# Optimization experiments

Measured on AMD Instinct MI355X. Metric: run time of the kernel, lower is better.

Reference implementation:

```python
"""Two layers of a bidirectional hybrid encoder trunk with parallel head groups.

Each layer (sandwich RMSNorm around every sub-layer):
  1. token mixing: one combined input projection feeds three parallel head groups
     (A differential attention, B LongNet-style dilated sliding-window attention,
     C multi-head latent attention). Their outputs are concatenated and passed
     through one output projection.
  2. cross-attention (4 heads) into 256 memory tokens.
  3. dense SwiGLU FFN.
Inputs:  x (BATCH, SEQ, D_MODEL) f32, mem (BATCH, 256, D_MODEL) f32,
         positions (BATCH, SEQ) int32, plus per-layer parameters stacked on a DEPTH axis.
Output:  (BATCH, SEQ, D_MODEL).
"""
import math
import jax, jax.numpy as jnp
from jax import lax
import numpy as np


D_MODEL = 1024
BATCH = 16
SEQ = 2048
DEPTH = 2

HEAD_DIM = 64
ROPE_THETA = 500000.0
ROT_DIM = HEAD_DIM // 4
NORM_EPS = 1e-6
Q_BLOCK = 128
NEG_INF = -1e30
N_NORMS = 7

A_HEADS = 4
A_QK_DIM = 64
A_V_DIM = 2 * A_QK_DIM
B_HEADS = 4
B_PATTERNS = ((128, 1), (512, 4), (2048, 16))
C_HEADS = 4
C_Q_RANK = 256
C_KV_RANK = 128
C_NOPE_DIM = 64
C_ROPE_DIM = 32
C_V_DIM = 64
MEM_LEN = 256
MEM_HEADS = 4
MEM_HEAD_DIM = 64
D_FF = -(-(8 * D_MODEL) // (3 * 256)) * 256

A_WIDTH = A_HEADS * A_V_DIM
B_WIDTH = B_HEADS * HEAD_DIM
C_WIDTH = C_HEADS * C_V_DIM
D_MIX = A_WIDTH + B_WIDTH + C_WIDTH
IN_SPLITS = (A_HEADS * 2 * A_QK_DIM, A_HEADS * 2 * A_QK_DIM, A_WIDTH,
             B_WIDTH, B_WIDTH, B_WIDTH, C_Q_RANK, C_KV_RANK, C_ROPE_DIM)
D_IN = sum(IN_SPLITS)


def rmsnorm(x, g):
    xf = x.astype(jnp.float32)
    y = xf * lax.rsqrt(jnp.mean(xf * xf, axis=-1, keepdims=True) + NORM_EPS)
    return (y * g.astype(jnp.float32)).astype(x.dtype)


def rope_tables(positions, dim):
    inv = ROPE_THETA ** (-jnp.arange(0, dim, 2, dtype=jnp.float32) / dim)
    ang = positions.astype(jnp.float32)[..., None] * inv
    return jnp.cos(ang), jnp.sin(ang)


def apply_rope(x, cos, sin):
    half = cos.shape[-1]
    shape = cos.shape[:2] + (1,) * (x.ndim - 3) + (half,)
    c = cos.reshape(shape).astype(x.dtype)
    s = sin.reshape(shape).astype(x.dtype)
    x1, x2 = x[..., :half], x[..., half:]
    return jnp.concatenate([x1 * c - x2 * s, x2 * c + x1 * s], axis=-1)


def partial_rope(x, cos, sin):
    rd = 2 * cos.shape[-1]
    return jnp.concatenate([apply_rope(x[..., :rd], cos, sin), x[..., rd:]], axis=-1)


def diff_attention(q, k, v, lam, subln_g, lam_init):
    B, S, H = q.shape[:3]
    nb = S // Q_BLOCK
    kh = k.transpose(0, 2, 3, 1, 4)
    vh = v.transpose(0, 2, 1, 3)
    qb = q.transpose(0, 2, 3, 1, 4).reshape(B, H, 2, nb, Q_BLOCK, A_QK_DIM)
    qb = qb.transpose(3, 0, 1, 2, 4, 5)
    scale = A_QK_DIM ** -0.5

    def block(q_blk):
        s = jnp.einsum('bhmqd,bhmkd->bhmqk', q_blk, kh).astype(jnp.float32) * scale
        p = jax.nn.softmax(s, axis=-1)
        w = p[:, :, 0] - lam * p[:, :, 1]
        return jnp.einsum('bhqk,bhkd->bhqd', w.astype(vh.dtype), vh)

    o = lax.map(block, qb)
    o = o.transpose(1, 0, 3, 2, 4).reshape(B, S, H, A_V_DIM)
    o = rmsnorm(o, subln_g) * (1.0 - lam_init)
    return o.reshape(B, S, H * A_V_DIM)


def dilated_branch(q, k, v, window, dilation):
    B, S, H, E = q.shape
    half = window // (2 * dilation)
    blk = half
    L = S // dilation
    Lp = -(-L // blk) * blk
    nb = Lp // blk

    def sub(t):
        return t.reshape(B, L, dilation, H, E).transpose(0, 2, 3, 1, 4)

    qs, ks, vs = sub(q), sub(k), sub(v)
    qb = jnp.pad(qs, ((0, 0), (0, 0), (0, 0), (0, Lp - L), (0, 0))).reshape(B, dilation, H, nb, blk, E)
    pad_kv = ((0, 0), (0, 0), (0, 0), (blk, Lp - L + blk), (0, 0))

    def band(t):
        tp = jnp.pad(t, pad_kv).reshape(B, dilation, H, nb + 2, blk, E)
        return jnp.concatenate([tp[:, :, :, 0:nb], tp[:, :, :, 1:nb + 1], tp[:, :, :, 2:nb + 2]], axis=4)

    kw, vw = band(ks), band(vs)
    jq = np.arange(nb)[:, None, None] * blk + np.arange(blk)[None, :, None]
    jk = (np.arange(nb)[:, None, None] - 1) * blk + np.arange(3 * blk)[None, None, :]
    valid = (np.abs(jq - jk) <= half) & (jk >= 0) & (jk < L)
    s = jnp.einsum('bdhnqe,bdhnke->bdhnqk', qb, kw).astype(jnp.float32) * (E ** -0.5)
    s = jnp.where(valid, s, NEG_INF)
    m = jnp.max(s, axis=-1, keepdims=True)
    e = jnp.exp(s - m)
    den = jnp.sum(e, axis=-1)
    o = jnp.einsum('bdhnqk,bdhnke->bdhnqe', e, vw.astype(jnp.float32)) / den[..., None]
    lse = m[..., 0] + jnp.log(den)
    o = o.reshape(B, dilation, H, Lp, E)[:, :, :, :L].transpose(0, 3, 1, 2, 4).reshape(B, S, H, E)
    lse = lse.reshape(B, dilation, H, Lp)[:, :, :, :L].transpose(0, 3, 1, 2).reshape(B, S, H)
    return o, lse


def dilated_attention(q, k, v):
    B, S, H, E = q.shape
    outs, lses = [], []
    for window, dilation in B_PATTERNS:
        o, lse = dilated_branch(q, k, v, window, dilation)
        outs.append(o)
        lses.append(lse)
    alpha = jax.nn.softmax(jnp.stack(lses, axis=0), axis=0)
    out = jnp.sum(alpha[..., None] * jnp.stack(outs, axis=0), axis=0)
    return out.astype(q.dtype).reshape(B, S, H * E)


def latent_attention(c_q, c_kv, k_rope, q_norm_g, kv_norm_g, w_q_up, w_kv_up, cos_c, sin_c):
    B, S, _ = c_q.shape
    nb = S // Q_BLOCK
    q = (rmsnorm(c_q, q_norm_g) @ w_q_up).reshape(B, S, C_HEADS, C_NOPE_DIM + C_ROPE_DIM)
    q_nope = q[..., :C_NOPE_DIM]
    q_rope = apply_rope(q[..., C_NOPE_DIM:], cos_c, sin_c)
    kv = (rmsnorm(c_kv, kv_norm_g) @ w_kv_up).reshape(B, S, C_HEADS, C_NOPE_DIM + C_V_DIM)
    kn = kv[..., :C_NOPE_DIM].transpose(0, 2, 1, 3)
    vh = kv[..., C_NOPE_DIM:].transpose(0, 2, 1, 3)
    kr = apply_rope(k_rope, cos_c, sin_c)
    qn = q_nope.transpose(0, 2, 1, 3).reshape(B, C_HEADS, nb, Q_BLOCK, C_NOPE_DIM).transpose(2, 0, 1, 3, 4)
    qr = q_rope.transpose(0, 2, 1, 3).reshape(B, C_HEADS, nb, Q_BLOCK, C_ROPE_DIM).transpose(2, 0, 1, 3, 4)
    scale = (C_NOPE_DIM + C_ROPE_DIM) ** -0.5

    def block(args):
        qn_b, qr_b = args
        s = (jnp.einsum('bhqd,bhkd->bhqk', qn_b, kn)
             + jnp.einsum('bhqr,bkr->bhqk', qr_b, kr)).astype(jnp.float32) * scale
        p = jax.nn.softmax(s, axis=-1)
        return jnp.einsum('bhqk,bhkd->bhqd', p.astype(vh.dtype), vh)

    o = lax.map(block, (qn, qr))
    return o.transpose(1, 0, 3, 2, 4).reshape(B, S, C_HEADS * C_V_DIM)


def memory_attention(h, mem_n, w_q, w_kv, w_o):
    B, S, _ = h.shape
    M = mem_n.shape[1]
    q = (h @ w_q).reshape(B, S, MEM_HEADS, MEM_HEAD_DIM)
    kv = (mem_n @ w_kv).reshape(B, M, 2, MEM_HEADS, MEM_HEAD_DIM)
    k, v = kv[:, :, 0], kv[:, :, 1]
    s = jnp.einsum('bqhd,bkhd->bhqk', q, k).astype(jnp.float32) * (MEM_HEAD_DIM ** -0.5)
    p = jax.nn.softmax(s, axis=-1)
    o = jnp.einsum('bhqk,bkhd->bqhd', p.astype(v.dtype), v).reshape(B, S, MEM_HEADS * MEM_HEAD_DIM)
    return o @ w_o


def setup_inputs(seed: int = 0) -> dict:
    key = jax.random.key(seed)
    ks = jax.random.split(key, 20)
    f32 = jnp.float32

    def nrm(k, shape, fan_in):
        return jax.random.normal(k, shape, f32) * (fan_in ** -0.5)

    def gain(k, shape):
        return 1.0 + 0.05 * jax.random.normal(k, shape, f32)

    x = jax.random.normal(ks[0], (BATCH, SEQ, D_MODEL), f32)
    mem = jax.random.normal(ks[1], (BATCH, MEM_LEN, D_MODEL), f32)
    offsets = jax.random.randint(ks[2], (BATCH, 1), 0, 4096, dtype=jnp.int32)
    positions = (offsets + jnp.arange(SEQ, dtype=jnp.int32)[None, :]).astype(jnp.int32)
    return {
        'x': x,
        'mem': mem,
        'positions': positions,
        'norm_gains': gain(ks[3], (DEPTH, N_NORMS, D_MODEL)),
        'w_in': nrm(ks[4], (DEPTH, D_MODEL, D_IN), D_MODEL),
        'w_out': nrm(ks[5], (DEPTH, D_MIX, D_MODEL), D_MIX),
        'diff_lambda': 0.1 * jax.random.normal(ks[6], (DEPTH, 4, A_QK_DIM), f32),
        'diff_subln': gain(ks[7], (DEPTH, A_V_DIM)),
        'mla_q_norm': gain(ks[8], (DEPTH, C_Q_RANK)),
        'mla_kv_norm': gain(ks[9], (DEPTH, C_KV_RANK)),
        'w_mla_q_up': nrm(ks[10], (DEPTH, C_Q_RANK, C_HEADS * (C_NOPE_DIM + C_ROPE_DIM)), C_Q_RANK),
        'w_mla_kv_up': nrm(ks[11], (DEPTH, C_KV_RANK, C_HEADS * (C_NOPE_DIM + C_V_DIM)), C_KV_RANK),
        'w_mem_q': nrm(ks[12], (DEPTH, D_MODEL, MEM_HEADS * MEM_HEAD_DIM), D_MODEL),
        'w_mem_kv': nrm(ks[13], (DEPTH, D_MODEL, 2 * MEM_HEADS * MEM_HEAD_DIM), D_MODEL),
        'w_mem_o': nrm(ks[14], (DEPTH, MEM_HEADS * MEM_HEAD_DIM, D_MODEL), MEM_HEADS * MEM_HEAD_DIM),
        'w_ffn_gate': nrm(ks[15], (DEPTH, D_MODEL, D_FF), D_MODEL),
        'w_ffn_up': nrm(ks[16], (DEPTH, D_MODEL, D_FF), D_MODEL),
        'w_ffn_down': nrm(ks[17], (DEPTH, D_FF, D_MODEL), D_FF),
    }


def reference(x, mem, positions, norm_gains, w_in, w_out, diff_lambda, diff_subln,
              mla_q_norm, mla_kv_norm, w_mla_q_up, w_mla_kv_up, w_mem_q, w_mem_kv,
              w_mem_o, w_ffn_gate, w_ffn_up, w_ffn_down):
    B, S, _ = x.shape
    cos_p, sin_p = rope_tables(positions, ROT_DIM)
    cos_c, sin_c = rope_tables(positions, C_ROPE_DIM)
    split_points = np.cumsum(IN_SPLITS)[:-1].tolist()
    for l in range(DEPTH):
        g = norm_gains[l]
        h = rmsnorm(x, g[0])
        qa, ka, va, qb, kb, vb, cq, ckv, kr = jnp.split(h @ w_in[l], split_points, axis=-1)
        lam_init = 0.8 - 0.6 * math.exp(-0.3 * l)
        lv = diff_lambda[l].astype(jnp.float32)
        lam = jnp.exp(jnp.sum(lv[0] * lv[1])) - jnp.exp(jnp.sum(lv[2] * lv[3])) + lam_init
        qa = partial_rope(qa.reshape(B, S, A_HEADS, 2, A_QK_DIM), cos_p, sin_p)
        ka = partial_rope(ka.reshape(B, S, A_HEADS, 2, A_QK_DIM), cos_p, sin_p)
        oa = diff_attention(qa, ka, va.reshape(B, S, A_HEADS, A_V_DIM), lam, diff_subln[l], lam_init)
        qb = partial_rope(qb.reshape(B, S, B_HEADS, HEAD_DIM), cos_p, sin_p)
        kb = partial_rope(kb.reshape(B, S, B_HEADS, HEAD_DIM), cos_p, sin_p)
        ob = dilated_attention(qb, kb, vb.reshape(B, S, B_HEADS, HEAD_DIM))
        oc = latent_attention(cq, ckv, kr, mla_q_norm[l], mla_kv_norm[l],
                              w_mla_q_up[l], w_mla_kv_up[l], cos_c, sin_c)
        mixed = jnp.concatenate([oa, ob, oc], axis=-1) @ w_out[l]
        x = x + rmsnorm(mixed, g[1])
        h = rmsnorm(x, g[2])
        mem_n = rmsnorm(mem, g[3])
        x = x + rmsnorm(memory_attention(h, mem_n, w_mem_q[l], w_mem_kv[l], w_mem_o[l]), g[4])
        h = rmsnorm(x, g[5])
        f = (jax.nn.silu(h @ w_ffn_gate[l]) * (h @ w_ffn_up[l])) @ w_ffn_down[l]
        x = x + rmsnorm(f, g[6])
    return x
```

## Files before the change

### kernel.hip

```cpp
#include <hip/hip_runtime.h>
#include <hip/hip_cooperative_groups.h>
#include <cstdio>
#include <cstdint>
namespace cg = cooperative_groups;

#define LAS __attribute__((address_space(3)))
constexpr int NWAVES = 8;
constexpr int LDS_BYTES = 147456;
constexpr int BATCH = 16, SEQ = 2048, DM = 1024, MTOK = BATCH * SEQ, DEPTH = 2;
constexpr int DIN = 2720, QKV_LD = 2816, DFF = 2816, MEML = 256, MEMTOK = BATCH * MEML;
constexpr float NORM_EPS = 1e-6f;
constexpr float LOG2E = 1.4426950408889634f;

#define XB_TMO      128
#define XB_XCNT(j)  (256  + 64 * (j))
#define XB_XSUB(j)  (1280 + 64 * (j))
#define XB_XGEN(j)  (2304 + 64 * (j))
#define XB_TOP      3328
#define XB_TOPGEN   3392
#define XCD_BAR_WORDS 3456
#define XB_SPIN_CAP (1u << 18)
__device__ __forceinline__ unsigned xb_ld(unsigned* p)              { return __hip_atomic_load(p, __ATOMIC_RELAXED, __HIP_MEMORY_SCOPE_AGENT); }
__device__ __forceinline__ unsigned xb_add(unsigned* p, unsigned v) { return __hip_atomic_fetch_add(p, v, __ATOMIC_RELAXED, __HIP_MEMORY_SCOPE_AGENT); }
__device__ __forceinline__ unsigned xb_xcc_id() { return (unsigned)__builtin_amdgcn_s_getreg((3 << 11) | 20) & 0xFu; }
#define XB_SPIN(cond, bar) do { unsigned _sp = 0; while (cond) { __builtin_amdgcn_s_sleep(1); \
    if ((++_sp & 255u) == 0u) { if (xb_ld(&(bar)[XB_TMO])) break; if (_sp > XB_SPIN_CAP) { atomicAdd(&(bar)[XB_TMO], 1u); break; } } } } while (0)
struct XcdBarrier { unsigned* bar; unsigned x; volatile LAS unsigned* st; };
__device__ __forceinline__ XcdBarrier xcd_barrier_post(unsigned* bar, volatile LAS unsigned* st) {
    XcdBarrier b; b.bar = bar; b.x = xb_xcc_id(); b.st = st;
    if (threadIdx.x == 0) (void)xb_add(&bar[XB_XCNT(b.x)], 1u);
    return b;
}
__device__ __forceinline__ void xcd_barrier_complete(unsigned* bar, unsigned x, unsigned& nloc, unsigned& nx) {
    const unsigned G = gridDim.x * gridDim.y * gridDim.z;
    unsigned sum, cnt, mine, sp = 0u;
    for (;;) {
        sum = 0u; cnt = 0u; mine = 0u;
#pragma unroll
        for (unsigned j = 0; j < 16; ++j) { const unsigned c = xb_ld(&bar[XB_XCNT(j)]); sum += c; cnt += (c > 0u) ? 1u : 0u; mine = (j == x) ? c : mine; }
        if (sum == G) break;
        __builtin_amdgcn_s_sleep(1);
        if ((++sp & 255u) == 0u) { if (xb_ld(&bar[XB_TMO])) break; if (sp > XB_SPIN_CAP) { atomicAdd(&bar[XB_TMO], 1u); break; } }
    }
    nloc = mine > 0u ? mine : 1u; nx = cnt > 0u ? cnt : 1u;
}
__device__ __forceinline__ void xcd_barrier(const XcdBarrier& b) {
    asm volatile("s_waitcnt vmcnt(0)" ::: "memory");
    __syncthreads();
    if (threadIdx.x == 0) {
        unsigned* bar = b.bar;
        __builtin_amdgcn_s_waitcnt(0);
        unsigned nloc = b.st[0], nx = b.st[1];
        if (nloc == 0u) { xcd_barrier_complete(bar, b.x, nloc, nx); b.st[0] = nloc; b.st[1] = nx; }
        const unsigned old = xb_add(&bar[XB_XSUB(b.x)], 1u);
        const unsigned gen = old / nloc;
        if (old + 1u == (gen + 1u) * nloc) {
            __builtin_amdgcn_fence(__ATOMIC_RELEASE, "agent");
            asm volatile("s_waitcnt vmcnt(0)" ::: "memory");
            const unsigned og = xb_add(&bar[XB_TOP], 1u);
            const unsigned tg = og / nx;
            if (og + 1u == (tg + 1u) * nx) xb_add(&bar[XB_TOPGEN], 1u);
            else XB_SPIN(xb_ld(&bar[XB_TOPGEN]) == tg, bar);
            __builtin_amdgcn_fence(__ATOMIC_ACQUIRE, "agent");
            xb_add(&bar[XB_XGEN(b.x)], 1u);
            asm volatile("s_waitcnt vmcnt(0)" ::: "memory");
        } else {
            XB_SPIN(xb_ld(&bar[XB_XGEN(b.x)]) == gen, bar);
            __builtin_amdgcn_fence(__ATOMIC_ACQUIRE, "agent");
            asm volatile("s_waitcnt vmcnt(0)" ::: "memory");
        }
    }
    __syncthreads();
}

namespace pg8 {
#define PG8_LAS __attribute__((address_space(3)))
typedef unsigned short bf16_t;
typedef short bf16x8 __attribute__((ext_vector_type(8)));
typedef float f32x4 __attribute__((ext_vector_type(4)));
typedef unsigned u32x4 __attribute__((ext_vector_type(4)));
constexpr int BM = 256, BK = 64, HALF = 128, HTB = HALF * BK * 2  , STAGE_BYTES = 8 * HTB, NXCD = 8, WGM = 8;

__host__ __device__ __forceinline__ int lds_byte(int r, int c) { const int st = (r >> 4) * 2 + (c >> 5), rr = r & 15, cc = c & 31, ob = rr * 64 + cc * 2; return st * 1024 + (ob ^ (((ob >> 9) & 1) << 5)); }
__host__ __device__ __forceinline__ void stage_rc(int b, int& R, int& C) { const int st = b / 1024, sb = b % 1024, swz = sb ^ (((sb >> 9) & 1) << 5); R = (st >> 1) * 16 + swz / 64; C = (st & 1) * 32 + (swz % 64) / 2; }
__host__ __device__ __forceinline__ int perm32(int rho) { const int n = rho >> 4, i = rho & 15; return 8 * (i >> 2) + 4 * n + (i & 3); }

struct Unit { int pm, pn; };
struct Gemm { const bf16_t* A; const bf16_t* Bt; int M, N, K, lda; };

struct StaticOrder {
    int nM, nN, nwg, G, c;
    __host__ __device__ void init(int M, int N, int G_, int c_) { nM = M / BM; nN = N / BM; nwg = nM * nN; G = G_; c = c_; }
    __host__ __device__ bool next(int i, Unit& u) const {
        const long L = (long)i * G + c; if (L >= nwg) return false;
        int wgid = (int)L; { const int q = nwg / NXCD, r = nwg % NXCD, xcd = wgid % NXCD, off = wgid / NXCD; wgid = (xcd < r ? xcd * (q + 1) : r * (q + 1) + (xcd - r) * q) + off; }
        const int nig = WGM * nN, gid = wgid / nig, fm = gid * WGM, gsz = (nM - fm) < WGM ? (nM - fm) : WGM;
        u.pm = fm + ((wgid % nig) % gsz); u.pn = (wgid % nig) / gsz; return true;
    }
    __device__ __forceinline__ void a_ready(const Unit&) const {}
    __device__ __forceinline__ void done(const Unit&) const {}
};

template <class Epi, class Sched, bool ALIGN_EPI = false, bool SP2 = false>
__device__ __forceinline__ void gemm_phase(PG8_LAS unsigned char* lds, const Gemm g, const Sched& S, const Epi& E) {
    int tid_ = threadIdx.x; asm volatile("" : "+v"(tid_));
    const int tid = tid_, wid = __builtin_amdgcn_readfirstlane(tid >> 6), lane = tid & 63, wr = wid >> 2, wc = wid & 3, fr = lane & 15, fq = lane >> 4;
    const int K = g.K, nt = K / BK;
    unsigned voffA[2], voffB[2];
#pragma unroll
    for (int i = 0; i < 2; ++i) { int R, C; stage_rc(tid * 16 + i * 8192, R, C); const int Rb = Epi::PERM ? ((R & ~31) + perm32(R & 31)) : R;
        voffA[i] = (unsigned)(R * g.lda + C) * 2u; voffB[i] = (unsigned)(Rb * K + C) * 2u; }
    const size_t kstep = (size_t)(BK * 2);
    const size_t hstepA = (size_t)HALF * g.lda * 2, hstepB = (size_t)HALF * K * 2;
    const size_t tstepA = 2 * hstepA, tstepB = 2 * hstepB;
    const unsigned ldsw = (unsigned)wid * 1024u;
    const int aoff = lds_byte(wr * 64 + fr, fq * 8), boff = lds_byte(wc * 32 + fr, fq * 8);
#define PG8_SA(b, h) (((b) * 2 + (h)) * HTB)
#define PG8_SB(b, h) ((4 + (b) * 2 + (h)) * HTB)
#define PG8_STAGE(bufoff, gbase, voff) do { _Pragma("unroll") for (int _i = 0; _i < 2; ++_i) \
        __builtin_amdgcn_global_load_lds((const unsigned*)((const char*)(gbase) + (voff)[_i]), (PG8_LAS unsigned*)(lds + (bufoff) + ldsw + _i * 8192), 16, 0, 0); } while (0)
#define PG8_LDA(dst, b, h) do { _Pragma("unroll") for (int m = 0; m < 4; ++m) _Pragma("unroll") for (int k = 0; k < 2; ++k) dst[m][k] = *(const PG8_LAS bf16x8*)(lds + PG8_SA(b, h) + aoff + m * 2048 + k * 1024); } while (0)
#define PG8_LDB(dst, b, h) do { _Pragma("unroll") for (int n = 0; n < 2; ++n) _Pragma("unroll") for (int k = 0; k < 2; ++k) dst[n][k] = *(const PG8_LAS bf16x8*)(lds + PG8_SB(b, h) + boff + n * 2048 + k * 1024); } while (0)
#define PG8_MMA(ai, bj, At, Bt) do { __builtin_amdgcn_s_setprio(1); _Pragma("unroll") for (int m = 0; m < 4; ++m) _Pragma("unroll") for (int n = 0; n < 2; ++n) _Pragma("unroll") for (int k = 0; k < 2; ++k) \
        acc[ai][bj][m][n] = __builtin_amdgcn_mfma_f32_16x16x32_bf16(Bt[n][k], At[m][k], acc[ai][bj][m][n], 0, 0, 0); __builtin_amdgcn_s_setprio(0); } while (0)
#define PG8_WAIT_V(n) asm volatile("s_waitcnt vmcnt(" #n ")" ::: "memory")
#define PG8_WAIT_L(n) asm volatile("s_waitcnt lgkmcnt(" #n ")" ::: "memory")
#define PG8_BAR __builtin_amdgcn_s_barrier()
#define PG8_SCHED __builtin_amdgcn_sched_barrier(0)
    Unit cur, nxt; int ui = 0;
    if (!S.next(0, cur)) return;
    f32x4 acc[2][2][4][2];
#pragma unroll
    for (int a = 0; a < 2; ++a)
#pragma unroll
        for (int b = 0; b < 2; ++b)
#pragma unroll
            for (int m = 0; m < 4; ++m)
#pragma unroll
                for (int n = 0; n < 2; ++n) acc[a][b][m][n] = (f32x4){0.f, 0.f, 0.f, 0.f};
    bf16x8 At[4][2], B0[2][2], B1[2][2];
    const char* cA = (const char*)g.A + (size_t)cur.pm * tstepA; const char* cB = (const char*)g.Bt + (size_t)cur.pn * tstepB;
    S.a_ready(cur);
    if constexpr (SP2) {
        PG8_STAGE(PG8_SB(0, 0), cB, voffB); PG8_STAGE(PG8_SB(0, 1), cB + hstepB, voffB); PG8_STAGE(PG8_SA(0, 0), cA, voffA); PG8_STAGE(PG8_SA(0, 1), cA + hstepA, voffA);
        if (wr == 1) PG8_BAR;
        PG8_WAIT_V(2); PG8_BAR;
        PG8_STAGE(PG8_SB(1, 0), cB + kstep, voffB); PG8_STAGE(PG8_SA(1, 0), cA + kstep, voffA); PG8_STAGE(PG8_SB(1, 1), cB + hstepB + kstep, voffB);
        PG8_WAIT_V(6); PG8_BAR;
    } else {
        PG8_STAGE(PG8_SB(0, 0), cB, voffB); PG8_STAGE(PG8_SA(0, 0), cA, voffA); PG8_STAGE(PG8_SB(0, 1), cB + hstepB, voffB); PG8_STAGE(PG8_SA(0, 1), cA + hstepA, voffA);
        if (wr == 1) PG8_BAR;
        PG8_WAIT_V(4); PG8_BAR;
        PG8_STAGE(PG8_SB(1, 0), cB + kstep, voffB); PG8_STAGE(PG8_SA(1, 0), cA + kstep, voffA); PG8_STAGE(PG8_SB(1, 1), cB + hstepB + kstep, voffB);
        PG8_WAIT_V(6); PG8_BAR;
    }
    for (;;) {
        const bool has_next = S.next(ui + 1, nxt);
        const char* nA = has_next ? (const char*)g.A + (size_t)nxt.pm * tstepA : cA; const char* nB = has_next ? (const char*)g.Bt + (size_t)nxt.pn * tstepB : cB;
        for (int t = 0; t < nt; t += 2) {
            const bool last = (t == nt - 2);
            const char* a1 = cA + (size_t)(t + 1) * kstep;
            const char* a2 = last ? nA : cA + (size_t)(t + 2) * kstep; const char* b2 = last ? nB : cB + (size_t)(t + 2) * kstep;
            const char* a3 = a2 + kstep; const char* b3 = b2 + kstep;
            if (last && has_next) S.a_ready(nxt);
            if constexpr (SP2) {
            PG8_LDB(B0, 0, 0); PG8_LDB(B1, 0, 1); PG8_SCHED; PG8_LDA(At, 0, 0); PG8_STAGE(PG8_SA(1, 1), a1 + hstepA, voffA);
            PG8_WAIT_V(8); PG8_WAIT_L(0); PG8_BAR; PG8_MMA(0, 0, At, B0); PG8_MMA(0, 1, At, B1); PG8_BAR; PG8_SCHED;
            PG8_LDA(At, 0, 1); PG8_STAGE(PG8_SB(0, 0), b2, voffB); PG8_STAGE(PG8_SB(0, 1), b2 + hstepB, voffB); PG8_STAGE(PG8_SA(0, 0), a2, voffA);
            PG8_WAIT_V(8); PG8_WAIT_L(0); PG8_BAR; PG8_MMA(1, 0, At, B0); PG8_MMA(1, 1, At, B1); PG8_BAR; PG8_SCHED;
            PG8_LDB(B0, 1, 0); PG8_LDB(B1, 1, 1); PG8_SCHED; PG8_LDA(At, 1, 0); PG8_STAGE(PG8_SA(0, 1), a2 + hstepA, voffA);
            PG8_WAIT_V(8); PG8_WAIT_L(0); PG8_BAR; PG8_MMA(0, 0, At, B0); PG8_MMA(0, 1, At, B1); PG8_BAR; PG8_SCHED;
            PG8_LDA(At, 1, 1); PG8_STAGE(PG8_SB(1, 0), b3, voffB); PG8_STAGE(PG8_SB(1, 1), b3 + hstepB, voffB); PG8_STAGE(PG8_SA(1, 0), a3, voffA);
            PG8_WAIT_V(8); PG8_WAIT_L(0); PG8_BAR; PG8_MMA(1, 0, At, B0); PG8_MMA(1, 1, At, B1); PG8_BAR; PG8_SCHED;
            } else {
            PG8_LDB(B0, 0, 0); PG8_SCHED; PG8_LDA(At, 0, 0); PG8_STAGE(PG8_SA(1, 1), a1 + hstepA, voffA);
            PG8_WAIT_L(8); PG8_BAR; PG8_WAIT_L(0); PG8_MMA(0, 0, At, B0); PG8_BAR; PG8_SCHED;
            PG8_LDB(B1, 0, 1); PG8_STAGE(PG8_SB(0, 0), b2, voffB);
            PG8_BAR; PG8_WAIT_L(0); PG8_MMA(0, 1, At, B1); PG8_BAR;
            PG8_LDA(At, 0, 1); PG8_STAGE(PG8_SA(0, 0), a2, voffA);
            PG8_BAR; PG8_WAIT_L(0); PG8_MMA(1, 0, At, B0); PG8_BAR; PG8_SCHED;
            PG8_STAGE(PG8_SB(0, 1), b2 + hstepB, voffB);
            PG8_WAIT_V(6); PG8_BAR; PG8_MMA(1, 1, At, B1); PG8_BAR;
            PG8_LDB(B0, 1, 0); PG8_SCHED; PG8_LDA(At, 1, 0); PG8_STAGE(PG8_SA(0, 1), a2 + hstepA, voffA);
            PG8_WAIT_L(8); PG8_BAR; PG8_WAIT_L(0); PG8_MMA(0, 0, At, B0); PG8_BAR; PG8_SCHED;
            PG8_LDB(B1, 1, 1); PG8_STAGE(PG8_SB(1, 0), b3, voffB);
            PG8_BAR; PG8_WAIT_L(0); PG8_MMA(0, 1, At, B1); PG8_BAR;
            PG8_LDA(At, 1, 1); PG8_STAGE(PG8_SA(1, 0), a3, voffA);
            PG8_BAR; PG8_WAIT_L(0); PG8_MMA(1, 0, At, B0); PG8_BAR; PG8_SCHED;
            PG8_STAGE(PG8_SB(1, 1), b3 + hstepB, voffB);
            PG8_WAIT_V(6); PG8_BAR; PG8_MMA(1, 1, At, B1); PG8_BAR;
            }
        }
        if constexpr (ALIGN_EPI) { if (wr == 0) PG8_BAR; }
        if constexpr (!Epi::AFTER_DRAIN) { E(acc, cur, wr, wc, fr, fq); S.done(cur); }
        if (!has_next) break;
#pragma unroll
        for (int a = 0; a < 2; ++a)
#pragma unroll
            for (int b = 0; b < 2; ++b)
#pragma unroll
                for (int m = 0; m < 4; ++m)
#pragma unroll
                    for (int n = 0; n < 2; ++n) acc[a][b][m][n] = (f32x4){0.f, 0.f, 0.f, 0.f};
        cur = nxt; cA = nA; cB = nB; ++ui;
        if constexpr (ALIGN_EPI) { if (wr == 1) PG8_BAR; }
    }
    PG8_WAIT_V(0);
    if constexpr (!ALIGN_EPI) { if (wr == 0) PG8_BAR; }
    PG8_BAR;
    if constexpr (Epi::AFTER_DRAIN) { E.fused(acc, cur, wr, wc, fr, fq, lds, wid, lane); S.done(cur); }
#undef PG8_SA
#undef PG8_SB
#undef PG8_STAGE
#undef PG8_LDA
#undef PG8_LDB
#undef PG8_MMA
#undef PG8_WAIT_V
#undef PG8_WAIT_L
#undef PG8_BAR
#undef PG8_SCHED
}
}

namespace pg8 {
__device__ __forceinline__ unsigned cvt_pk_bf16(float lo, float hi) { unsigned r; asm volatile("v_cvt_pk_bf16_f32 %0, %1, %2" : "=v"(r) : "v"(lo), "v"(hi)); return r; }
__device__ __forceinline__ void store8(bf16_t* p, const f32x4 v0, const f32x4 v1) {
    u32x4 w; w.x = cvt_pk_bf16(v0[0], v0[1]); w.y = cvt_pk_bf16(v0[2], v0[3]); w.z = cvt_pk_bf16(v1[0], v1[1]); w.w = cvt_pk_bf16(v1[2], v1[3]);
    *(u32x4*)p = w;
}
__device__ __forceinline__ void rot4(f32x4& a, f32x4& b, const f32x4 c, const f32x4 s) {
    const f32x4 x1 = a, x2 = b; a = x1 * c - x2 * s; b = x2 * c + x1 * s;
}
struct EpiPlain {
    static constexpr bool PERM = true, AFTER_DRAIN = false;
    bf16_t* O; int ldc; const float* rs;
    __device__ __forceinline__ void operator()(const f32x4 (&acc)[2][2][4][2], const Unit& u, int wr, int wc, int fr, int fq) const {
        const int row0 = u.pm * BM + wr * 64 + fr, col0 = u.pn * BM + wc * 32 + 8 * fq;
#pragma unroll
        for (int ai = 0; ai < 2; ++ai)
#pragma unroll
            for (int m = 0; m < 4; ++m) { const int row = row0 + ai * HALF + m * 16; bf16_t* rowp = O + (size_t)row * ldc + col0;
                const float sc = rs ? rs[row] : 1.0f;
#pragma unroll
                for (int bj = 0; bj < 2; ++bj) store8(rowp + bj * HALF, acc[ai][bj][m][0] * sc, acc[ai][bj][m][1] * sc);
                asm volatile("" ::: "memory"); }
    }
};
struct EpiQKV {
    static constexpr bool PERM = true, AFTER_DRAIN = false;
    bf16_t* O; const float* ropeP; const float* ropeC; float* cqssq; float* ckvssq; const float* rs;
    __device__ __forceinline__ void operator()(const f32x4 (&acc)[2][2][4][2], const Unit& u, int wr, int wc, int fr, int fq) const {
        const int pn = u.pn;
        const int row0 = u.pm * BM + wr * 64 + fr, col0 = pn * BM + wc * 32 + 8 * fq;
        const bool rope64 = ((pn < 4) || pn == 6 || pn == 7) && !(wc & 1) && (fq < 2);
        const bool ropekr = (pn == 10) && (wc == 0);
#pragma unroll
        for (int ai = 0; ai < 2; ++ai)
#pragma unroll
            for (int m = 0; m < 4; ++m) {
                const int row = row0 + ai * HALF + m * 16;
                f32x4 v[2][2];
#pragma unroll
                for (int bj = 0; bj < 2; ++bj) { v[bj][0] = acc[ai][bj][m][0] * rs[row]; v[bj][1] = acc[ai][bj][m][1] * rs[row]; }
                if (rope64) {
                    const f32x4 c = *(const f32x4*)(ropeP + (size_t)row * 16 + fq * 4), s = *(const f32x4*)(ropeP + (size_t)row * 16 + 8 + fq * 4);
                    rot4(v[0][0], v[0][1], c, s); rot4(v[1][0], v[1][1], c, s);
                }
                if (ropekr) {
                    const f32x4 c = *(const f32x4*)(ropeC + (size_t)row * 32 + fq * 4), s = *(const f32x4*)(ropeC + (size_t)row * 32 + 16 + fq * 4);
                    rot4(v[1][0], v[1][1], c, s);
                }
                if (pn == 9 || pn == 10) {
                    float ss = 0.f;
#pragma unroll
                    for (int e = 0; e < 4; ++e) ss += v[0][0][e] * v[0][0][e] + v[0][1][e] * v[0][1][e];
                    if (pn == 9) {
#pragma unroll
                        for (int e = 0; e < 4; ++e) ss += v[1][0][e] * v[1][0][e] + v[1][1][e] * v[1][1][e];
                    }
                    ss += __shfl_xor(ss, 16); ss += __shfl_xor(ss, 32);
                    if (fq == 0) { float* dst = (pn == 9) ? cqssq : ckvssq; dst[(size_t)row * 4 + wc] = ss; }
                }
                bf16_t* rowp = O + (size_t)row * QKV_LD + col0;
                store8(rowp, v[0][0], v[0][1]); store8(rowp + HALF, v[1][0], v[1][1]);
                asm volatile("" ::: "memory");
            }
    }
};
template <bool ROPE, int NCOLS> struct EpiMLA {
    static constexpr bool PERM = true, AFTER_DRAIN = false;
    bf16_t* O; const float* ssq; const float* ropeC;
    __device__ __forceinline__ void operator()(const f32x4 (&acc)[2][2][4][2], const Unit& u, int wr, int wc, int fr, int fq) const {
        const int row0 = u.pm * BM + wr * 64 + fr, col0 = u.pn * BM + wc * 32 + 8 * fq;
#pragma unroll
        for (int ai = 0; ai < 2; ++ai)
#pragma unroll
            for (int m = 0; m < 4; ++m) {
                const int row = row0 + ai * HALF + m * 16;
                const f32x4 p = *(const f32x4*)(ssq + (size_t)row * 4);
                const float rstd = __builtin_amdgcn_rsqf(((p[0] + p[1]) + (p[2] + p[3])) * (1.0f / NCOLS) + NORM_EPS);
#pragma unroll
                for (int bj = 0; bj < 2; ++bj) {
                    const int c0 = col0 + bj * HALF;
                    f32x4 v0 = acc[ai][bj][m][0] * rstd, v1 = acc[ai][bj][m][1] * rstd;
                    if (ROPE) { const int w = c0 % 96;
                        if (c0 < 384 && w >= 64) { const int f = (w - 64) >> 3;
                            const f32x4 c = *(const f32x4*)(ropeC + (size_t)row * 32 + f * 4), s = *(const f32x4*)(ropeC + (size_t)row * 32 + 16 + f * 4);
                            rot4(v0, v1, c, s); } }
                    store8(O + (size_t)row * 512 + c0, v0, v1);
                }
                asm volatile("" ::: "memory");
            }
    }
};
struct EpiSwiGLU {
    static constexpr bool PERM = true, AFTER_DRAIN = false;
    bf16_t* O; const float* rs;
    __device__ __forceinline__ void operator()(const f32x4 (&acc)[2][2][4][2], const Unit& u, int wr, int wc, int fr, int fq) const {
        const int row0 = u.pm * BM + wr * 64 + fr, col0 = u.pn * HALF + wc * 32 + 8 * fq;
#pragma unroll
        for (int ai = 0; ai < 2; ++ai)
#pragma unroll
            for (int m = 0; m < 4; ++m) {
                f32x4 hh[2]; const float sc = rs[row0 + ai * HALF + m * 16];
#pragma unroll
                for (int n = 0; n < 2; ++n) { const f32x4 g = acc[ai][0][m][n] * sc, uu = acc[ai][1][m][n] * sc;
#pragma unroll
                    for (int e = 0; e < 4; ++e) hh[n][e] = g[e] * uu[e] * __builtin_amdgcn_rcpf(1.0f + __builtin_amdgcn_exp2f(-g[e] * LOG2E)); }
                store8(O + (size_t)(row0 + ai * HALF + m * 16) * DFF + col0, hh[0], hh[1]);
                asm volatile("" ::: "memory");
            }
    }
};
}

typedef unsigned short bf16_t;
namespace att {
using bf16x8 = __attribute__((ext_vector_type(8))) short;
using s16x4  = __attribute__((ext_vector_type(4))) short;
using f32x16 = __attribute__((ext_vector_type(16))) float;
using u32x4  = __attribute__((ext_vector_type(4))) unsigned;
#define SBAR() __builtin_amdgcn_sched_barrier(0)
__device__ __forceinline__ int crow(int r, int hi) { return (r & 3) + 8 * (r >> 2) + 4 * hi; }
__device__ __forceinline__ unsigned cvtpk(float lo, float hi) { unsigned r; asm volatile("v_cvt_pk_bf16_f32 %0, %1, %2" : "=v"(r) : "v"(lo), "v"(hi)); return r; }
__device__ __forceinline__ unsigned short f2bf(float f) { unsigned u = __builtin_bit_cast(unsigned, f); return (unsigned short)((u + 0x7fffu + ((u >> 16) & 1u)) >> 16); }
__device__ __forceinline__ int ka_off(int row, int c) { return row * 128 + ((c ^ ((row >> 1) & 7)) << 4); }
__device__ __forceinline__ int kb_off(int row, int c) { return row * 64 + ((c ^ ((row >> 2) & 3)) << 4); }
template <int NCB> __device__ __forceinline__ int v_st(int k, int c) { const int kk = (k & ~0xC) | ((k & 4) << 1) | ((k & 8) >> 1); return ((kk >> 3) * NCB + (c >> 5)) * 512 + ((kk & 7) * 32 + (c & 31)) * 2; }
__device__ __forceinline__ int v_rd_base(int lane) { return ((lane & 3) << 3) | (((lane >> 2) & 3) << 6) | (((lane >> 4) & 1) << 5) | (((lane >> 5) & 1) << 8); }
template <int NCB> constexpr int v_rd_off(int d0, int ks, int half) { return d0 * 512 + ks * (2 * NCB * 512) + half * (NCB * 512); }
template <int OFF> __device__ __forceinline__ s16x4 tr_read(unsigned vb) {
    s16x4 r; asm volatile("ds_read_b64_tr_b16 %0, %1 offset:%2" : "=&v"(r) : "v"(vb), "i"(OFF) : "memory"); return r;
}
template <int D0, int NCB> __device__ __forceinline__ void pv_one(f32x16& od, unsigned vb, bf16x8 pa0, bf16x8 pa1, bf16x8 pa2, bf16x8 pa3) {
    const s16x4 l0 = tr_read<v_rd_off<NCB>(D0, 0, 0)>(vb), h0 = tr_read<v_rd_off<NCB>(D0, 0, 1)>(vb), l1 = tr_read<v_rd_off<NCB>(D0, 1, 0)>(vb), h1 = tr_read<v_rd_off<NCB>(D0, 1, 1)>(vb);
    const s16x4 l2 = tr_read<v_rd_off<NCB>(D0, 2, 0)>(vb), h2 = tr_read<v_rd_off<NCB>(D0, 2, 1)>(vb), l3 = tr_read<v_rd_off<NCB>(D0, 3, 0)>(vb), h3 = tr_read<v_rd_off<NCB>(D0, 3, 1)>(vb);
    asm volatile("s_waitcnt lgkmcnt(0)" ::: "memory"); SBAR();
#define ATT_PK(L, H) (bf16x8){L[0], L[1], L[2], L[3], H[0], H[1], H[2], H[3]}
    od = __builtin_amdgcn_mfma_f32_32x32x16_bf16(pa0, ATT_PK(l0, h0), od, 0, 0, 0);
    od = __builtin_amdgcn_mfma_f32_32x32x16_bf16(pa1, ATT_PK(l1, h1), od, 0, 0, 0);
    od = __builtin_amdgcn_mfma_f32_32x32x16_bf16(pa2, ATT_PK(l2, h2), od, 0, 0, 0);
    od = __builtin_amdgcn_mfma_f32_32x32x16_bf16(pa3, ATT_PK(l3, h3), od, 0, 0, 0);
#undef ATT_PK
}
template <int NCB> __device__ __forceinline__ void pv_all(f32x16* o, unsigned vb, bf16x8 pa0, bf16x8 pa1, bf16x8 pa2, bf16x8 pa3) {
    pv_one<0, NCB>(o[0], vb, pa0, pa1, pa2, pa3); pv_one<1, NCB>(o[1], vb, pa0, pa1, pa2, pa3);
    if constexpr (NCB == 4) { pv_one<2, NCB>(o[2], vb, pa0, pa1, pa2, pa3); pv_one<3, NCB>(o[3], vb, pa0, pa1, pa2, pa3); }
}
constexpr float THR = 8.f;
__device__ __forceinline__ float rowmax32(const f32x16& p0, const f32x16& p1) {
    float pmax = p0[0];
#pragma unroll
    for (int r = 1; r < 16; ++r) pmax = fmaxf(pmax, p0[r]);
#pragma unroll
    for (int r = 0; r < 16; ++r) pmax = fmaxf(pmax, p1[r]);
    auto rr = __builtin_amdgcn_permlane32_swap(__float_as_uint(pmax), __float_as_uint(pmax), false, false);
    return fmaxf(__uint_as_float(rr[0]), __uint_as_float(rr[1]));
}
__device__ __forceinline__ void partialSM(f32x16& p0, f32x16& p1, float& m_reg, float& alpha) {
    const float pmax = rowmax32(p0, p1);
    float mn;
    if (__builtin_expect(__all(pmax - m_reg <= THR), 1)) { mn = m_reg; alpha = 1.f; }
    else { mn = fmaxf(m_reg, pmax); alpha = __builtin_amdgcn_exp2f(m_reg - mn); m_reg = mn; }
#pragma unroll
    for (int r = 0; r < 16; ++r) { p0[r] -= mn; p1[r] -= mn; }
#pragma unroll
    for (int r = 0; r < 16; ++r) p0[r] = __builtin_amdgcn_exp2f(p0[r]);
}
#define ATT_PK4(P, BASE, OUT) do { unsigned a0 = cvtpk(P[BASE + 0], P[BASE + 1]), a1 = cvtpk(P[BASE + 2], P[BASE + 3]);   \
    unsigned b0 = cvtpk(P[BASE + 4], P[BASE + 5]), b1 = cvtpk(P[BASE + 6], P[BASE + 7]);                              \
    auto r0 = __builtin_amdgcn_permlane32_swap(a0, b0, false, false); auto r1 = __builtin_amdgcn_permlane32_swap(a1, b1, false, false); \
    u32x4 w = {r0[0], r1[0], r0[1], r1[1]}; OUT = __builtin_bit_cast(bf16x8, w); } while (0)
__device__ __forceinline__ void finishSM(f32x16& p0, f32x16& p1, float alpha, float& l_reg, bf16x8& pa0, bf16x8& pa1, bf16x8& pa2, bf16x8& pa3) {
#pragma unroll
    for (int r = 0; r < 16; ++r) p1[r] = __builtin_amdgcn_exp2f(p1[r]);
    float ps = 0;
#pragma unroll
    for (int r = 0; r < 16; ++r) ps += p0[r];
#pragma unroll
    for (int r = 0; r < 16; ++r) ps += p1[r];
    { auto rr = __builtin_amdgcn_permlane32_swap(__float_as_uint(ps), __float_as_uint(ps), false, false); ps = __uint_as_float(rr[0]) + __uint_as_float(rr[1]); }
    l_reg = l_reg * alpha + ps;
    ATT_PK4(p0, 0, pa0); ATT_PK4(p0, 8, pa1); ATT_PK4(p1, 0, pa2); ATT_PK4(p1, 8, pa3);
}
template <int NA, int NB> __device__ __forceinline__ void qkt(f32x16& p0, f32x16& p1, const LAS unsigned char* KAs, const LAS unsigned char* KBs, const bf16x8* qr, int r32, int hi) {
    p0 = f32x16{}; p1 = f32x16{};
#pragma unroll
    for (int d0 = 0; d0 < NA; ++d0) { const int o = ka_off(r32, d0 * 2 + hi);
        const bf16x8 b0 = *(const LAS bf16x8*)(KAs + o), b1 = *(const LAS bf16x8*)(KAs + o + 4096);
        p0 = __builtin_amdgcn_mfma_f32_32x32x16_bf16(b0, qr[d0], p0, 0, 0, 0);
        p1 = __builtin_amdgcn_mfma_f32_32x32x16_bf16(b1, qr[d0], p1, 0, 0, 0); }
#pragma unroll
    for (int d0 = 0; d0 < NB; ++d0) { const int o = kb_off(r32, d0 * 2 + hi);
        const bf16x8 b0 = *(const LAS bf16x8*)(KBs + o), b1 = *(const LAS bf16x8*)(KBs + o + 2048);
        p0 = __builtin_amdgcn_mfma_f32_32x32x16_bf16(b0, qr[NA + d0], p0, 0, 0, 0);
        p1 = __builtin_amdgcn_mfma_f32_32x32x16_bf16(b1, qr[NA + d0], p1, 0, 0, 0); }
}
template <int DQKA, int DQKB, int DV> struct PassLay {
    static constexpr int VB = 64 * DV * 2, KAB = 64 * DQKA * 2, KBB = 64 * DQKB * 2, BUF = VB + KAB + KBB, WS_OFF = 2 * BUF, TOTAL = 2 * BUF + NWAVES * 256;
};
template <int DQKA, int DQKB, int DV>
__device__ __forceinline__ void attn_pass(const bf16_t* __restrict__ Qrow, const bf16_t* __restrict__ KA, int ldka, const bf16_t* __restrict__ KB, int ldkb,
                                          const bf16_t* __restrict__ V, int ldv, int NT, LAS unsigned char* lds, f32x16 (&o)[DV / 32], float& l_out) {
    constexpr int NA = DQKA / 16, NB = DQKB / 16, NCB = DV / 32, NVC = DV / 64;
    using L = PassLay<DQKA, DQKB, DV>;
    int tid_ = threadIdx.x; asm volatile("" : "+v"(tid_));
    const int tid = tid_, wid = tid >> 6, lane = tid & 63, r32 = lane & 31, hi = lane >> 5;
    LAS float* al_l = (LAS float*)(lds + L::WS_OFF) + wid * 64 + 32;
    float m_reg = -1e30f, l_reg = 0.f;
#pragma unroll
    for (int d = 0; d < DV / 32; ++d) o[d] = f32x16{};
    bf16x8 qr[NA + NB];
#pragma unroll
    for (int d0 = 0; d0 < NA + NB; ++d0) qr[d0] = *(const bf16x8*)(Qrow + d0 * 16 + hi * 8);
    const int vr0 = (NVC == 2) ? (tid >> 4) : (tid >> 3), vc = (NVC == 2) ? ((tid & 15) * 8) : ((tid & 7) * 8);
    const int vst0 = v_st<NCB>(vr0, vc), vst1 = v_st<NCB>(32 + vr0, vc);
    const int kar = tid >> 3, kac = tid & 7, kast = ka_off(kar, kac);
    const int kbr = (tid >> 2) & 63, kbc = tid & 3, kbst = kb_off(kbr, kbc);
    const bool kbon = (NB > 0) && (tid < 256);
    const unsigned vb0 = (unsigned)(uintptr_t)lds + (unsigned)v_rd_base(lane);
    struct Slot { bf16x8 v0, v1, ka, kb; } sS;
#define ATT_SLOAD(s, k0) do { (s).v0 = *(const bf16x8*)(V + (size_t)((k0) + vr0) * ldv + vc); \
        if (NVC == 2) (s).v1 = *(const bf16x8*)(V + (size_t)((k0) + 32 + vr0) * ldv + vc); \
        (s).ka = *(const bf16x8*)(KA + (size_t)((k0) + kar) * ldka + kac * 8); \
        if (kbon) (s).kb = *(const bf16x8*)(KB + (size_t)((k0) + kbr) * ldkb + kbc * 8); } while (0)
#define ATT_SWRITE(b, s) do { *(LAS bf16x8*)(lds + (b) * L::BUF + vst0) = (s).v0; \
        if (NVC == 2) *(LAS bf16x8*)(lds + (b) * L::BUF + vst1) = (s).v1; \
        *(LAS bf16x8*)(lds + (b) * L::BUF + L::VB + kast) = (s).ka; \
        if (kbon) *(LAS bf16x8*)(lds + (b) * L::BUF + L::VB + L::KAB + kbst) = (s).kb; } while (0)
#define ATT_RESC(a) do { if (__any((a) < 1.f)) { if (hi == 0) al_l[r32] = (a); asm volatile("s_waitcnt lgkmcnt(0)" ::: "memory"); \
        _Pragma("unroll") for (int d = 0; d < DV / 32; ++d) _Pragma("unroll") for (int r = 0; r < 16; ++r) o[d][r] *= al_l[crow(r, hi)]; } } while (0)
#define ATT_K0A (lds + L::VB)
#define ATT_K0B (lds + L::VB + L::KAB)
#define ATT_K1A (lds + L::BUF + L::VB)
#define ATT_K1B (lds + L::BUF + L::VB + L::KAB)
    f32x16 pA0, pA1, pB0, pB1; float alA, alB; bf16x8 pa0, pa1, pa2, pa3;
    __syncthreads();
    ATT_SLOAD(sS, 0); ATT_SWRITE(0, sS); ATT_SLOAD(sS, 64); __syncthreads();
    qkt<NA, NB>(pA0, pA1, ATT_K0A, ATT_K0B, qr, r32, hi); partialSM(pA0, pA1, m_reg, alA);
    ATT_SWRITE(1, sS); if (2 < NT) ATT_SLOAD(sS, 128);
    __syncthreads();
    for (int j = 1; j + 1 < NT; j += 2) {
        SBAR(); qkt<NA, NB>(pB0, pB1, ATT_K1A, ATT_K1B, qr, r32, hi);
        finishSM(pA0, pA1, alA, l_reg, pa0, pa1, pa2, pa3); SBAR();
        pv_all<NCB>(o, vb0, pa0, pa1, pa2, pa3); partialSM(pB0, pB1, m_reg, alB);
        __syncthreads(); ATT_SWRITE(0, sS); ATT_SLOAD(sS, (j + 2) * 64);
        ATT_RESC(alB); __syncthreads();
        SBAR(); qkt<NA, NB>(pA0, pA1, ATT_K0A, ATT_K0B, qr, r32, hi);
        finishSM(pB0, pB1, alB, l_reg, pa0, pa1, pa2, pa3); SBAR();
        pv_all<NCB>(o, vb0 + L::BUF, pa0, pa1, pa2, pa3); partialSM(pA0, pA1, m_reg, alA);
        __syncthreads(); ATT_SWRITE(1, sS); if (j + 3 < NT) ATT_SLOAD(sS, (j + 3) * 64);
        ATT_RESC(alA); __syncthreads();
    }
    SBAR(); qkt<NA, NB>(pB0, pB1, ATT_K1A, ATT_K1B, qr, r32, hi);
    finishSM(pA0, pA1, alA, l_reg, pa0, pa1, pa2, pa3); SBAR();
    pv_all<NCB>(o, vb0, pa0, pa1, pa2, pa3); partialSM(pB0, pB1, m_reg, alB);
    ATT_RESC(alB);
    finishSM(pB0, pB1, alB, l_reg, pa0, pa1, pa2, pa3); SBAR();
    pv_all<NCB>(o, vb0 + L::BUF, pa0, pa1, pa2, pa3);
    l_out = l_reg;
#undef ATT_SLOAD
#undef ATT_SWRITE
#undef ATT_RESC
#undef ATT_K0A
#undef ATT_K0B
#undef ATT_K1A
#undef ATT_K1B
}
__device__ __forceinline__ void row_recip(float l_reg, LAS float* ws, int r32, int hi, float (&rli)[16]) {
    if (hi == 0) ws[r32] = l_reg;
    asm volatile("s_waitcnt lgkmcnt(0)" ::: "memory");
#pragma unroll
    for (int r = 0; r < 16; ++r) rli[r] = __builtin_amdgcn_rcpf(ws[crow(r, hi)]);
}
}

constexpr size_t MiB = 1u << 20;
constexpr size_t WS_CTL = 0, CTL_ZERO_BYTES = 1 * MiB;
constexpr size_t WS_MISC = 1 * MiB;
constexpr size_t WS_ROPEP = 2 * MiB;
constexpr size_t WS_ROPEC = 4 * MiB;
constexpr size_t WS_CQSSQ = 8 * MiB, WS_CKVSSQ = 8 * MiB + 512 * 1024;
constexpr size_t WS_W = 10 * MiB, W_LAYER = 28 * MiB;
constexpr size_t W_IN = 0, W_OUT = 5632 * 1024, W_MQ = 7680 * 1024, W_MKV = 8 * MiB, W_MO = 9 * MiB, W_GU = 9728 * 1024, W_DN = 20992 * 1024, W_QUP = 26 * MiB, W_KVUP = 26 * MiB + 256 * 1024;
constexpr size_t WS_MEMN = 66 * MiB;
constexpr size_t WS_MKV = 74 * MiB;
constexpr size_t WS_XB = 82 * MiB;
constexpr size_t WS_RS = 9 * MiB;
constexpr size_t WS_MIX = 146 * MiB;
constexpr size_t WS_R2 = 210 * MiB;
constexpr size_t WS_R1 = 274 * MiB;
constexpr size_t WS_STASH = 450 * MiB;
constexpr size_t WS_END = 482 * MiB;
static_assert(W_OUT == (size_t)2816 * 1024 * 2 && W_GU + (size_t)5632 * 1024 * 2 == W_DN && W_DN + (size_t)1024 * 2816 * 2 <= W_QUP && W_KVUP + 512 * 128 * 2 <= W_LAYER, "weight map");

struct Args { const void* in[18]; float* out; unsigned char* ws; int ph_lo, ph_hi; };
struct Frame {
    LAS unsigned char* lds;
    int tid, lane, wave, vcu, G;
    const __attribute__((address_space(4))) Args* a;
#define FIN(name, i, T) __device__ __forceinline__ const T* name() const { return (const T*)a->in[i]; }
    FIN(x, 0, float) FIN(mem, 1, float) FIN(pos, 2, int) FIN(gains, 3, float) FIN(w_in, 4, float) FIN(w_out, 5, float) FIN(dlam, 6, float) FIN(subln, 7, float)
    FIN(qnorm, 8, float) FIN(kvnorm, 9, float) FIN(w_qup, 10, float) FIN(w_kvup, 11, float) FIN(w_mq, 12, float) FIN(w_mkv, 13, float) FIN(w_mo, 14, float)
    FIN(w_gate, 15, float) FIN(w_up, 16, float) FIN(w_down, 17, float)
#undef FIN
    __device__ __forceinline__ float* out() const { return a->out; }
    __device__ __forceinline__ unsigned char* ws() const { return a->ws; }
#define FWS(name, off, T) __device__ __forceinline__ T* name() const { return (T*)(a->ws + (off)); }
    FWS(misc, WS_MISC, float) FWS(ropeP, WS_ROPEP, float) FWS(ropeC, WS_ROPEC, float) FWS(cqssq, WS_CQSSQ, float) FWS(ckvssq, WS_CKVSSQ, float) FWS(stash, WS_STASH, float)
    FWS(XB, WS_XB, bf16_t) FWS(RS, WS_RS, float) FWS(MEMN, WS_MEMN, bf16_t) FWS(MKV, WS_MKV, bf16_t) FWS(MIX, WS_MIX, bf16_t) FWS(QC, WS_R2, bf16_t) FWS(KVC, WS_R2 + 32 * MiB, bf16_t) FWS(BR, WS_R2, bf16_t)
    FWS(QKV, WS_R1, bf16_t) FWS(H, WS_R1, bf16_t) FWS(MQ, WS_R1, bf16_t) FWS(MO, WS_R1 + 16 * MiB, bf16_t)
#undef FWS
};
__device__ __forceinline__ bf16_t* wptr(const Frame& F, int l, size_t off) { return (bf16_t*)(F.ws() + WS_W + (size_t)l * W_LAYER + off); }
__device__ __forceinline__ float wave_sum(float v) {
#pragma unroll
    for (int o = 1; o < 64; o <<= 1) v += __shfl_xor(v, o);
    return v;
}
__device__ __forceinline__ float bf2f(unsigned short u) { return __uint_as_float((unsigned)u << 16); }
typedef float f32x4_t __attribute__((ext_vector_type(4)));
typedef unsigned u32x2_t __attribute__((ext_vector_type(2)));

__device__ __forceinline__ void unit_A(const Frame& F, int l, int b, int h, int qb) {
    using namespace att;
    const int wid = F.wave, lane = F.lane, r32 = lane & 31, hi = lane >> 5;
    const int row0 = b * SEQ + qb * 256 + wid * 32;
    const bf16_t* kbase = F.QKV() + (size_t)(b * SEQ) * QKV_LD;
    float* stash = F.stash() + ((size_t)(blockIdx.x * NWAVES + wid) * 64) * 64 + lane;
    LAS float* ws = (LAS float*)(F.lds + PassLay<64, 0, 128>::WS_OFF) + wid * 64;
    f32x16 o[4]; float lsum; float rli[16];
#pragma unroll 1
    for (int map = 0; map < 2; ++map) {
        attn_pass<64, 0, 128>(F.QKV() + (size_t)(row0 + r32) * QKV_LD + h * 128 + map * 64, kbase + 512 + h * 128 + map * 64, QKV_LD, nullptr, 0,
                              kbase + 1024 + h * 128, QKV_LD, SEQ / 64, F.lds, o, lsum);
        row_recip(lsum, ws, r32, hi, rli);
        if (map == 0) {
#pragma unroll
            for (int d = 0; d < 4; ++d) { float* sp = stash + d * 1024; asm volatile("" : "+v"(sp));
#pragma unroll
                for (int r = 0; r < 16; ++r) sp[r * 64] = o[d][r] * rli[r]; }
        } else {
            const float lam = F.misc()[l], oml = F.misc()[2 + l];
#pragma unroll
            for (int d = 0; d < 4; ++d) { const float* sp = stash + d * 1024; asm volatile("" : "+v"(sp));
#pragma unroll
                for (int r = 0; r < 16; ++r) o[d][r] = sp[r * 64] - lam * (o[d][r] * rli[r]); }
            float gn[4];
#pragma unroll
            for (int d = 0; d < 4; ++d) gn[d] = F.subln()[l * 128 + d * 32 + r32] * oml;
            bf16_t* mixb = F.MIX() + (size_t)(row0 + 4 * hi) * DM + h * 128 + r32;
#pragma unroll
            for (int r = 0; r < 16; ++r) {
                float s = (o[0][r] * o[0][r] + o[1][r] * o[1][r]) + (o[2][r] * o[2][r] + o[3][r] * o[3][r]);
                s += __shfl_xor(s, 1); s += __shfl_xor(s, 2); s += __shfl_xor(s, 4); s += __shfl_xor(s, 8); s += __shfl_xor(s, 16);
                const float rstd = 1.0f / sqrtf(s * (1.0f / 128.0f) + NORM_EPS);
                bf16_t* dst = mixb + (size_t)((r & 3) + 8 * (r >> 2)) * DM; asm volatile("" : "+v"(dst));
#pragma unroll
                for (int d = 0; d < 4; ++d) dst[d * 32] = f2bf(o[d][r] * rstd * gn[d]);
            }
        }
    }
}
__device__ __forceinline__ void unit_C(const Frame& F, int b, int h, int qb) {
    using namespace att;
    const int wid = F.wave, lane = F.lane, r32 = lane & 31, hi = lane >> 5;
    const int row0 = b * SEQ + qb * 256 + wid * 32;
    LAS float* ws = (LAS float*)(F.lds + PassLay<64, 32, 64>::WS_OFF) + wid * 64;
    f32x16 o[2]; float lsum; float rli[16];
    const bf16_t* kvb = F.KVC() + (size_t)(b * SEQ) * 512 + h * 128;
    attn_pass<64, 32, 64>(F.QC() + (size_t)(row0 + r32) * 512 + h * 96, kvb, 512, F.QKV() + (size_t)(b * SEQ) * QKV_LD + 2688, QKV_LD, kvb + 64, 512, SEQ / 64, F.lds, o, lsum);
    row_recip(lsum, ws, r32, hi, rli);
    bf16_t* outb = F.MIX() + (size_t)(row0 + 4 * hi) * DM + 768 + h * 64 + r32;
#pragma unroll
    for (int r = 0; r < 16; ++r) { bf16_t* dst = outb + (size_t)((r & 3) + 8 * (r >> 2)) * DM; asm volatile("" : "+v"(dst));
#pragma unroll
        for (int d = 0; d < 2; ++d) dst[d * 32] = f2bf(o[d][r] * rli[r]); }
}
__device__ __forceinline__ void unit_M(const Frame& F, int l, int b, int h, int qb) {
    using namespace att;
    const int wid = F.wave, lane = F.lane, r32 = lane & 31, hi = lane >> 5;
    const int row0 = b * SEQ + qb * 256 + wid * 32;
    LAS float* ws = (LAS float*)(F.lds + PassLay<64, 0, 64>::WS_OFF) + wid * 64;
    f32x16 o[2]; float lsum; float rli[16];
    const bf16_t* kvb = F.MKV() + (size_t)l * MEMTOK * 512 + (size_t)(b * MEML) * 512 + h * 64;
    attn_pass<64, 0, 64>(F.MQ() + (size_t)(row0 + r32) * 256 + h * 64, kvb, 512, nullptr, 0, kvb + 256, 512, MEML / 64, F.lds, o, lsum);
    row_recip(lsum, ws, r32, hi, rli);
    bf16_t* outb = F.MO() + (size_t)(row0 + 4 * hi) * 256 + h * 64 + r32;
#pragma unroll
    for (int r = 0; r < 16; ++r) { bf16_t* dst = outb + (size_t)((r & 3) + 8 * (r >> 2)) * 256; asm volatile("" : "+v"(dst));
#pragma unroll
        for (int d = 0; d < 2; ++d) dst[d * 32] = f2bf(o[d][r] * rli[r]); }
}
__device__ __forceinline__ void dil_tile(int ti, int a, int r4, int& kb0, int& stride, int& lim, int& cls) {
    if (ti < 3) { const int t = (ti == 0) ? 1 : (ti == 1 ? 0 : 2); kb0 = 128 * a - 256 + 256 * t + r4; stride = 4; lim = 256; cls = -1; }
    else if (ti < 7) { const int t = ti - 3; kb0 = 128 * a - 64 + 64 * t; stride = 1; lim = 64; cls = -1; }
    else { const int c = (ti - 7) / 3, t = (ti - 7) % 3; kb0 = 128 * a - 1024 + 1024 * t + 4 * c + r4; stride = 16; lim = 1024; cls = c; }
}
__device__ __forceinline__ int clampi(int v, int lo, int hi) { return v < lo ? lo : (v > hi ? hi : v); }
#define DIL_LOADK(KF, ti_) do { int kb0_, st_, lim_, cls_; dil_tile((ti_) < 19 ? (ti_) : 18, a, r4, kb0_, st_, lim_, cls_); \
        const bf16_t* kp0_ = base + (size_t)clampi(kb0_ + st_ * r32, 0, SEQ - 1) * QKV_LD + 1792 + h * 64 + hi * 8; \
        const bf16_t* kp1_ = base + (size_t)clampi(kb0_ + st_ * (32 + r32), 0, SEQ - 1) * QKV_LD + 1792 + h * 64 + hi * 8; \
        _Pragma("unroll") for (int d0 = 0; d0 < 4; ++d0) { KF[d0] = *(const bf16x8*)(kp0_ + d0 * 16); KF[4 + d0] = *(const bf16x8*)(kp1_ + d0 * 16); } } while (0)
#define DIL_STEP(KF, KN, ti_) do { int kb0, stride, lim, cls; dil_tile((ti_), a, r4, kb0, stride, lim, cls); \
        DIL_LOADK(KN, (ti_) + 1); \
        if (!(kb0 + 63 * stride < 0 || kb0 >= SEQ)) { \
        bf16x8 VF[8]; \
        _Pragma("unroll") for (int i = 0; i < 8; ++i) VF[i] = *(const bf16x8*)(base + (size_t)clampi(kb0 + stride * (8 * i + (lane >> 3)), 0, SEQ - 1) * QKV_LD + 2048 + h * 64 + (lane & 7) * 8); \
        f32x16 p0 = f32x16{}, p1 = f32x16{}; \
        _Pragma("unroll") for (int d0 = 0; d0 < 4; ++d0) { p0 = __builtin_amdgcn_mfma_f32_32x32x16_bf16(KF[d0], qr[d0], p0, 0, 0, 0); p1 = __builtin_amdgcn_mfma_f32_32x32x16_bf16(KF[4 + d0], qr[d0], p1, 0, 0, 0); } \
        const bool clsok = (cls < 0) || ((r32 & 3) == cls); \
        _Pragma("unroll") for (int r = 0; r < 16; ++r) { \
            const int kpa = kb0 + stride * crow(r, hi), kpb = kpa + 32 * stride; const int da = kpa - pq, db = kpb - pq; \
            const bool va = clsok && kpa >= 0 && kpa < SEQ && da <= lim && da >= -lim; const bool vbb = clsok && kpb >= 0 && kpb < SEQ && db <= lim && db >= -lim; \
            p0[r] = va ? p0[r] : -1e30f; p1[r] = vbb ? p1[r] : -1e30f; } \
        const float pmax = rowmax32(p0, p1); const float mn = fmaxf(m_reg, pmax), alpha = __builtin_amdgcn_exp2f(m_reg - mn); m_reg = mn; \
        float ps = 0.f; \
        _Pragma("unroll") for (int r = 0; r < 16; ++r) { p0[r] = __builtin_amdgcn_exp2f(p0[r] - mn); p1[r] = __builtin_amdgcn_exp2f(p1[r] - mn); ps += p0[r] + p1[r]; } \
        { auto rr = __builtin_amdgcn_permlane32_swap(__float_as_uint(ps), __float_as_uint(ps), false, false); ps = __uint_as_float(rr[0]) + __uint_as_float(rr[1]); } \
        l_reg = l_reg * alpha + ps; \
        if (hi == 0) ws[32 + r32] = alpha; \
        bf16x8 pa0, pa1, pa2, pa3; ATT_PK4(p0, 0, pa0); ATT_PK4(p0, 8, pa1); ATT_PK4(p1, 0, pa2); ATT_PK4(p1, 8, pa3); \
        _Pragma("unroll") for (int i = 0; i < 8; ++i) *(LAS bf16x8*)(vl + v_st<2>(8 * i + (lane >> 3), (lane & 7) * 8)) = VF[i]; \
        asm volatile("s_waitcnt lgkmcnt(0)" ::: "memory"); \
        _Pragma("unroll") for (int d = 0; d < 2; ++d) _Pragma("unroll") for (int r = 0; r < 16; ++r) o[d][r] *= ws[32 + crow(r, hi)]; \
        pv_all<2>(o, vb, pa0, pa1, pa2, pa3); } } while (0)
__device__ __forceinline__ void dil_unit(const Frame& F, int b, int h, int r4, int a) {
    using namespace att;
    const int wid = F.wave, lane = F.lane, r32 = lane & 31, hi = lane >> 5;
    LAS unsigned char* vl = F.lds + wid * 8192;
    LAS float* ws = (LAS float*)(F.lds + 65536) + wid * 64;
    const unsigned vb = (unsigned)(uintptr_t)vl + (unsigned)v_rd_base(lane);
    const bf16_t* base = F.QKV() + (size_t)(b * SEQ) * QKV_LD;
    const int pq = 128 * a + 4 * r32 + r4;
    bf16x8 qr[4];
#pragma unroll
    for (int d0 = 0; d0 < 4; ++d0) qr[d0] = *(const bf16x8*)(base + (size_t)pq * QKV_LD + 1536 + h * 64 + d0 * 16 + hi * 8);
    float m_reg = -1e30f, l_reg = 0.f; f32x16 o[2]; o[0] = f32x16{}; o[1] = f32x16{};
    bf16x8 kA[8], kB[8];
    DIL_LOADK(kA, 0);
#pragma unroll 1
    for (int ti = 0; ti < 19; ti += 2) {
        DIL_STEP(kA, kB, ti);
        if (ti + 1 < 19) DIL_STEP(kB, kA, ti + 1);
    }
    float rli[16];
    row_recip(l_reg, ws, r32, hi, rli);
    bf16_t* outb = F.MIX() + (size_t)(b * SEQ + 128 * a + 16 * hi + r4) * DM + 512 + h * 64 + r32;
#pragma unroll
    for (int r = 0; r < 16; ++r) { bf16_t* dst = outb + (size_t)(4 * ((r & 3) + 8 * (r >> 2))) * DM; asm volatile("" : "+v"(dst));
#pragma unroll
        for (int d = 0; d < 2; ++d) dst[d * 32] = f2bf(o[d][r] * rli[r]); }
}
#undef DIL_LOADK
#undef DIL_STEP

__device__ __forceinline__ void row_pass(const Frame& F, const bf16_t* xb_in, const bf16_t* br, const float* g, bf16_t* xb_out, float* rs_out, float* fout) {
    const int gw = blockIdx.x * NWAVES + F.wave, NGW = F.G * NWAVES, lane = F.lane;
    f32x4_t gv[4];
#pragma unroll
    for (int j = 0; j < 4; ++j) gv[j] = *(const f32x4_t*)(g + 256 * j + 4 * lane);
    for (int m = gw; m < MTOK; m += NGW) {
        f32x4_t bv[4], xv[4]; float s = 0.f;
#pragma unroll
        for (int j = 0; j < 4; ++j) { const u32x2_t w = *(const u32x2_t*)(br + (size_t)m * DM + 256 * j + 4 * lane), xw = *(const u32x2_t*)(xb_in + (size_t)m * DM + 256 * j + 4 * lane);
            bv[j][0] = __uint_as_float(w.x << 16); bv[j][1] = __uint_as_float(w.x & 0xffff0000u); bv[j][2] = __uint_as_float(w.y << 16); bv[j][3] = __uint_as_float(w.y & 0xffff0000u);
            xv[j][0] = __uint_as_float(xw.x << 16); xv[j][1] = __uint_as_float(xw.x & 0xffff0000u); xv[j][2] = __uint_as_float(xw.y << 16); xv[j][3] = __uint_as_float(xw.y & 0xffff0000u);
            s += (bv[j][0] * bv[j][0] + bv[j][1] * bv[j][1]) + (bv[j][2] * bv[j][2] + bv[j][3] * bv[j][3]); }
        const float rb = 1.0f / sqrtf(wave_sum(s) * (1.0f / DM) + NORM_EPS);
#pragma unroll
        for (int j = 0; j < 4; ++j) xv[j] = xv[j] + bv[j] * rb * gv[j];
        if (fout) {
#pragma unroll
            for (int j = 0; j < 4; ++j) *(f32x4_t*)(fout + (size_t)m * DM + 256 * j + 4 * lane) = xv[j];
        } else {
            float s2 = 0.f;
#pragma unroll
            for (int j = 0; j < 4; ++j) { u32x2_t w; w.x = pg8::cvt_pk_bf16(xv[j][0], xv[j][1]); w.y = pg8::cvt_pk_bf16(xv[j][2], xv[j][3]);
                *(u32x2_t*)(xb_out + (size_t)m * DM + 256 * j + 4 * lane) = w;
                const float a0 = __uint_as_float(w.x << 16), a1 = __uint_as_float(w.x & 0xffff0000u), a2 = __uint_as_float(w.y << 16), a3 = __uint_as_float(w.y & 0xffff0000u);
                s2 += (a0 * a0 + a1 * a1) + (a2 * a2 + a3 * a3); }
            const float rx = 1.0f / sqrtf(wave_sum(s2) * (1.0f / DM) + NORM_EPS);
            if (lane == 0) rs_out[m] = rx;
        }
    }
}
__device__ __forceinline__ void norm_row(const float* src, bf16_t* dst, int lane) {
    f32x4_t v[4]; float s = 0.f;
#pragma unroll
    for (int j = 0; j < 4; ++j) { v[j] = *(const f32x4_t*)(src + 256 * j + 4 * lane); s += (v[j][0] * v[j][0] + v[j][1] * v[j][1]) + (v[j][2] * v[j][2] + v[j][3] * v[j][3]); }
    const float r = 1.0f / sqrtf(wave_sum(s) * (1.0f / DM) + NORM_EPS);
#pragma unroll
    for (int j = 0; j < 4; ++j) { u32x2_t w; w.x = pg8::cvt_pk_bf16(v[j][0] * r, v[j][1] * r); w.y = pg8::cvt_pk_bf16(v[j][2] * r, v[j][3] * r);
        *(u32x2_t*)(dst + 256 * j + 4 * lane) = w; }
}

__constant__ float ROPE_INV[24] = {1.000000000e+00f, 1.939227447e-01f, 3.760603093e-02f, 7.292664737e-03f, 1.414213562e-03f, 2.742481757e-04f, 5.318295897e-05f, 1.031338538e-05f, 1.000000000e+00f, 4.403666027e-01f, 1.939227447e-01f, 8.539710029e-02f, 3.760603093e-02f, 1.656044008e-02f, 7.292664737e-03f, 3.211445995e-03f, 1.414213562e-03f, 6.227724219e-04f, 2.742481757e-04f, 1.207697374e-04f, 5.318295897e-05f, 2.341999896e-05f, 1.031338538e-05f, 4.541670481e-06f};
__device__ __forceinline__ void cast_row(const float* src, bf16_t* dst, float* rs, int lane) {
    float s = 0.f;
#pragma unroll
    for (int j = 0; j < 4; ++j) { const f32x4_t v = *(const f32x4_t*)(src + 256 * j + 4 * lane); s += (v[0] * v[0] + v[1] * v[1]) + (v[2] * v[2] + v[3] * v[3]);
        u32x2_t w; w.x = pg8::cvt_pk_bf16(v[0], v[1]); w.y = pg8::cvt_pk_bf16(v[2], v[3]); *(u32x2_t*)(dst + 256 * j + 4 * lane) = w; }
    const float r = 1.0f / sqrtf(wave_sum(s) * (1.0f / DM) + NORM_EPS);
    if (lane == 0) *rs = r;
}
__device__ __forceinline__ int orig16(int p) { return (p & 3) | ((p & 4) << 1) | ((p & 8) >> 1); }
__device__ __forceinline__ int origkr(int p) { return (p & 3) + 4 * (p >> 3) + 16 * ((p >> 2) & 1); }
constexpr int N_WKINDS = 9;
__device__ __forceinline__ int witems(int kind) {
    return kind == 0 ? 16 * 88 : kind == 1 ? 16 * 32 : kind == 2 ? 16 * 8 : kind == 3 ? 16 * 16 : kind == 4 ? 4 * 32 : kind == 5 ? 16 * 176 : kind == 6 ? 44 * 32 : kind == 7 ? 4 * 16 : 2 * 16;
}
__device__ __forceinline__ void wmap(int kind, int n, int& src, float& scale, bool& second) {
    src = n; scale = 1.f; second = false;
    if (kind == 0) {
        if (n >= DIN) { src = -1; return; }
        const bool qsec = (n < 512) || (n >= 1536 && n < 1792);
        const bool ropesec = (n < 1024) || (n >= 1536 && n < 2048);
        if (qsec) scale = 0.125f * LOG2E;
        if (ropesec && (n & 63) < 16) src = (n & ~15) | orig16(n & 15);
        if (n >= 2688) src = 2688 + origkr(n - 2688);
    } else if (kind == 2) { scale = 0.125f * LOG2E; }
    else if (kind == 5) { const int t = n >> 8, bj = (n >> 7) & 1, j = n & 127; src = t * 128 + j; second = (bj != 0); }
    else if (kind == 7) {
        if (n >= 384) { src = -1; return; }
        const int h = n / 96, w = n - 96 * h; src = 96 * h + (w < 64 ? w : 64 + origkr(w - 64)); scale = 0.10206207261596575f * LOG2E;
    }
}
__device__ __forceinline__ void prep_item(const Frame& F, int l, int kind, int item, LAS float* scr, int lane) {
    const float* g = F.gains() + (size_t)l * 7 * DM;
    const float* W; const float* W2 = nullptr; const float* gain = nullptr; bf16_t* dst; int K, Nsrc, Ndst;
    if (kind == 0)      { W = F.w_in() + (size_t)l * DM * DIN; gain = g; dst = wptr(F, l, W_IN); K = DM; Nsrc = DIN; Ndst = QKV_LD; }
    else if (kind == 1) { W = F.w_out() + (size_t)l * DM * DM; dst = wptr(F, l, W_OUT); K = DM; Nsrc = DM; Ndst = DM; }
    else if (kind == 2) { W = F.w_mq() + (size_t)l * DM * 256; gain = g + 2 * DM; dst = wptr(F, l, W_MQ); K = DM; Nsrc = 256; Ndst = 256; }
    else if (kind == 3) { W = F.w_mkv() + (size_t)l * DM * 512; gain = g + 3 * DM; dst = wptr(F, l, W_MKV); K = DM; Nsrc = 512; Ndst = 512; }
    else if (kind == 4) { W = F.w_mo() + (size_t)l * 256 * DM; dst = wptr(F, l, W_MO); K = 256; Nsrc = DM; Ndst = DM; }
    else if (kind == 5) { W = F.w_gate() + (size_t)l * DM * DFF; W2 = F.w_up() + (size_t)l * DM * DFF; gain = g + 5 * DM; dst = wptr(F, l, W_GU); K = DM; Nsrc = DFF; Ndst = 2 * DFF; }
    else if (kind == 6) { W = F.w_down() + (size_t)l * DFF * DM; dst = wptr(F, l, W_DN); K = DFF; Nsrc = DM; Ndst = DM; }
    else if (kind == 7) { W = F.w_qup() + (size_t)l * 256 * 384; gain = F.qnorm() + l * 256; dst = wptr(F, l, W_QUP); K = 256; Nsrc = 384; Ndst = 512; }
    else                { W = F.w_kvup() + (size_t)l * 128 * 512; gain = F.kvnorm() + l * 128; dst = wptr(F, l, W_KVUP); K = 128; Nsrc = 512; Ndst = 512; }
    const int nblk = Ndst / 32, kb = item / nblk, nb = item % nblk, k0 = 64 * kb, n0 = 32 * nb;
    int src; float scale; bool second; wmap(kind, n0 + (lane & 31), src, scale, second);
    if (second) W = W2;
#pragma unroll 8
    for (int i = 0; i < 32; ++i) { const int kk = 2 * i + (lane >> 5); float v = 0.f;
        if (src >= 0) { v = W[(size_t)(k0 + kk) * Nsrc + src] * scale; if (gain) v *= gain[k0 + kk]; }
        scr[kk * 33 + (lane & 31)] = v; }
    asm volatile("s_waitcnt lgkmcnt(0)" ::: "memory");
    const int c = lane & 7;
#pragma unroll
    for (int j = 0; j < 4; ++j) { const int n = (lane >> 3) + 8 * j; const LAS float* s = scr + (8 * c) * 33 + n;
        pg8::u32x4 o4; o4.x = pg8::cvt_pk_bf16(s[0 * 33], s[1 * 33]); o4.y = pg8::cvt_pk_bf16(s[2 * 33], s[3 * 33]); o4.z = pg8::cvt_pk_bf16(s[4 * 33], s[5 * 33]); o4.w = pg8::cvt_pk_bf16(s[6 * 33], s[7 * 33]);
        *(pg8::u32x4*)(dst + (size_t)(n0 + n) * K + k0 + 8 * c) = o4; }
    asm volatile("s_waitcnt lgkmcnt(0)" ::: "memory");
}
__device__ __forceinline__ void prologue(const Frame& F) {
    LAS float* scr = (LAS float*)(F.lds + F.wave * 16384);
    const int gw = blockIdx.x * NWAVES + F.wave, NGW = F.G * NWAVES;
    int per_layer = 0;
#pragma unroll
    for (int k = 0; k < N_WKINDS; ++k) per_layer += witems(k);
    for (int it = gw; it < 2 * per_layer; it += NGW) {
        const int l = it / per_layer; int r = it - l * per_layer, kind = 0;
        while (r >= witems(kind)) { r -= witems(kind); ++kind; }
        prep_item(F, l, kind, r, scr, F.lane);
    }
    for (int m = gw; m < MTOK; m += NGW) cast_row(F.x() + (size_t)m * DM, F.XB() + (size_t)m * DM, F.RS() + m, F.lane);
    for (int m = gw; m < MEMTOK; m += NGW) norm_row(F.mem() + (size_t)m * DM, F.MEMN() + (size_t)m * DM, F.lane);
    const int gt = blockIdx.x * (NWAVES * 64) + F.tid, NGT = F.G * NWAVES * 64;
    for (int i = gt; i < MTOK * 24; i += NGT) {
        const int row = i / 24, f = i - row * 24;
        const float p = (float)F.pos()[row];
        const float inv = ROPE_INV[f];
        const float ang = p * inv;
        const double t = (double)ang * 0.15915494309189535; const float fr = (float)(t - rint(t));
        const float cs = __builtin_amdgcn_cosf(fr), sn = __builtin_amdgcn_sinf(fr);
        if (f < 8) { F.ropeP()[(size_t)row * 16 + f] = cs; F.ropeP()[(size_t)row * 16 + 8 + f] = sn; }
        else { const int ff = f - 8; F.ropeC()[(size_t)row * 32 + ff] = cs; F.ropeC()[(size_t)row * 32 + 16 + ff] = sn; }
    }
    if (blockIdx.x == 0 && F.tid < 2) {
        const int l = F.tid; const float* lv = F.dlam() + l * 4 * 64; float s01 = 0.f, s23 = 0.f;
        for (int i = 0; i < 64; ++i) { s01 += lv[i] * lv[64 + i]; s23 += lv[128 + i] * lv[192 + i]; }
        const float lam_init = 0.8f - 0.6f * expf(-0.3f * (float)l);
        F.misc()[l] = expf(s01) - expf(s23) + lam_init; F.misc()[2 + l] = 1.0f - lam_init;
    }
}

constexpr int N_PHASES = 3 + 12 * DEPTH;
constexpr int ATT_LDS_MAX = att::PassLay<64, 0, 128>::TOTAL;
static_assert(ATT_LDS_MAX <= 131072 && att::PassLay<64, 32, 64>::TOTAL <= 131072, "attention LDS");

__global__ void __launch_bounds__(NWAVES * 64, 2) mk_fwd(Args args) {
    extern __shared__ __attribute__((aligned(16))) unsigned char lds_raw[];
    cg::grid_group grid = cg::this_grid();
    Frame F;
    F.lds = (LAS unsigned char*)lds_raw;
    F.tid = threadIdx.x; F.lane = F.tid & 63; F.wave = __builtin_amdgcn_readfirstlane(F.tid >> 6);
    F.G = gridDim.x; { const int bx = blockIdx.x; F.vcu = (F.G % 8 == 0) ? (bx % 8) * (F.G / 8) + bx / 8 : bx; }
    const __attribute__((address_space(4))) Args* ap = (const __attribute__((address_space(4))) Args*)__builtin_amdgcn_kernarg_segment_ptr();
    F.a = ap;
    unsigned char* ws = F.ws();

    volatile LAS unsigned* misc_lds = (volatile LAS unsigned*)(F.lds + 131072);
    for (int u = F.tid; u < 64; u += NWAVES * 64) misc_lds[u] = 0u;
    __syncthreads();
    XcdBarrier bar = xcd_barrier_post((unsigned*)(ws + WS_CTL) + 4096, misc_lds + 8);

    int ph = args.ph_lo, rep = 0;
    while (ph < args.ph_hi) {
        { int t_ = threadIdx.x; asm volatile("" : "+v"(t_)); F.tid = t_; F.lane = t_ & 63; F.wave = __builtin_amdgcn_readfirstlane(t_ >> 6); const __attribute__((address_space(4))) Args* a_ = ap; asm volatile("" : "+s"(a_)); F.a = a_; }
        int l = 0, k = -1;
        if (ph == 0) k = -1; else if (ph <= 2) { k = -2; l = ph - 1; } else { l = (ph - 3) / 12; k = (ph - 3) % 12; }
#ifndef PROBE_MASK
#define PROBE_MASK 0
#endif
        const int nrep = (k >= 0 && ((PROBE_MASK >> k) & 1)) ? 2 : 1;
        if (k == -1) {
#ifndef NO_PRO
            prologue(F);
#endif
        } else if (k == -2 || k == 3 || k == 5 || k == 7 || k == 10) {
            pg8::Gemm g; pg8::EpiPlain E; int c = (int)blockIdx.x;
            if (k == -2) { g = pg8::Gemm{F.MEMN(), wptr(F, l, W_MKV), MEMTOK, 512, DM, DM}; E = pg8::EpiPlain{F.MKV() + (size_t)l * MEMTOK * 512, 512, nullptr}; c = (c + 128 * l) % F.G; }
            else if (k == 3) { g = pg8::Gemm{F.MIX(), wptr(F, l, W_OUT), MTOK, DM, DM, DM}; E = pg8::EpiPlain{F.BR(), DM, nullptr}; }
            else if (k == 5) { g = pg8::Gemm{F.XB(), wptr(F, l, W_MQ), MTOK, 256, DM, DM}; E = pg8::EpiPlain{F.MQ(), 256, F.RS()}; }
            else if (k == 7) { g = pg8::Gemm{F.MO(), wptr(F, l, W_MO), MTOK, DM, 256, 256}; E = pg8::EpiPlain{F.BR(), DM, nullptr}; }
            else { g = pg8::Gemm{F.H(), wptr(F, l, W_DN), MTOK, DM, DFF, DFF}; E = pg8::EpiPlain{F.BR(), DM, nullptr}; }
            pg8::StaticOrder S; S.init(g.M, g.N, F.G, c);
#ifndef NO_PLAIN
            pg8::gemm_phase<pg8::EpiPlain, pg8::StaticOrder, true, true>(F.lds, g, S, E);
#endif
        } else if (k == 0) {
            pg8::Gemm g{F.XB(), wptr(F, l, W_IN), MTOK, QKV_LD, DM, DM}; pg8::StaticOrder S; S.init(MTOK, QKV_LD, F.G, (int)blockIdx.x);
            pg8::EpiQKV E{F.QKV(), F.ropeP(), F.ropeC(), F.cqssq(), F.ckvssq(), F.RS()};
#ifndef NO_QKV
            pg8::gemm_phase<pg8::EpiQKV, pg8::StaticOrder, true, true>(F.lds, g, S, E);
#endif
        } else if (k == 1) {
            int kq = 256, kkv = 128; asm volatile("" : "+s"(kq), "+s"(kkv));
            { pg8::Gemm g{F.QKV() + 2304, wptr(F, l, W_QUP), MTOK, 512, kq, QKV_LD}; pg8::StaticOrder S; S.init(MTOK, 512, F.G, (int)blockIdx.x);
              pg8::EpiMLA<true, 256> E{F.QC(), F.cqssq(), F.ropeC()};
#ifndef NO_MLA
              pg8::gemm_phase<pg8::EpiMLA<true, 256>, pg8::StaticOrder, true, true>(F.lds, g, S, E);
#endif
 }
            { pg8::Gemm g{F.QKV() + 2560, wptr(F, l, W_KVUP), MTOK, 512, kkv, QKV_LD}; pg8::StaticOrder S; S.init(MTOK, 512, F.G, (int)blockIdx.x);
              pg8::EpiMLA<false, 128> E{F.KVC(), F.ckvssq(), F.ropeC()};
#ifndef NO_MLA
              pg8::gemm_phase<pg8::EpiMLA<false, 128>, pg8::StaticOrder, true, true>(F.lds, g, S, E);
#endif
 }
        } else if (k == 2) {
#ifndef PROBE_SUB
#define PROBE_SUB 7
#endif
            const int sub = (rep + 1 < nrep) ? PROBE_SUB : 7;
#ifndef NO_A
            if (sub & 1) {
#pragma unroll 1
            for (int i = 0; i < 2; ++i) { const int u = 2 * F.vcu + i; unit_A(F, l, u >> 5, (u >> 3) & 3, u & 7); } }
#endif
#ifndef NO_C
            if (sub & 2) {
#pragma unroll 1
            for (int i = 0; i < 2; ++i) { const int u = 2 * F.vcu + i; unit_C(F, u >> 5, (u >> 3) & 3, u & 7); } }
#endif
            __syncthreads();
#ifndef NO_B
            if (sub & 4) {
#pragma unroll 1
            for (int i = 0; i < 2; ++i) { const int w = (F.vcu * NWAVES + F.wave) + 2048 * i; dil_unit(F, w >> 8, (w >> 6) & 3, (w >> 4) & 3, w & 15); } }
#endif
        } else if (k == 4 || k == 8 || k == 11) {
            const float* g = F.gains() + (size_t)l * 7 * DM + (k == 4 ? 1 : (k == 8 ? 4 : 6)) * DM;
#ifndef NO_ROW
            const bool last = (k == 11 && l == DEPTH - 1);
            if (rep + 1 < nrep) row_pass(F, F.XB(), F.BR(), g, F.MIX(), F.cqssq(), last ? (float*)F.QKV() : nullptr);
            else row_pass(F, F.XB(), F.BR(), g, F.XB(), F.RS(), last ? F.out() : nullptr);
#endif
        } else if (k == 6) {
#ifndef NO_M
#pragma unroll 1
            for (int i = 0; i < 2; ++i) { const int u = 2 * F.vcu + i; unit_M(F, l, u >> 5, (u >> 3) & 3, u & 7); }
#endif
        } else if (k == 9) {
            pg8::Gemm g{F.XB(), wptr(F, l, W_GU), MTOK, 2 * DFF, DM, DM}; pg8::StaticOrder S; S.init(MTOK, 2 * DFF, F.G, (int)blockIdx.x);
            pg8::EpiSwiGLU E{F.H(), F.RS()};
#ifndef NO_GU
            pg8::gemm_phase<pg8::EpiSwiGLU, pg8::StaticOrder, true, true>(F.lds, g, S, E);
#endif
        }
        if (rep + 1 < nrep) { xcd_barrier(bar); ++rep; continue; }
        if (ph + 1 < args.ph_hi && !(ph == 1 || ph == 2)) {
            if (ph == 0) { __threadfence(); grid.sync(); } else xcd_barrier(bar);
        }
        ++ph; rep = 0;
    }
}

extern "C" void kernel_launch(void* const* d_in, const int* in_sizes, int n_in, void* d_out, int out_size, void* d_ws, size_t ws_size, hipStream_t stream) {
    static int grid = 0;
    if (grid == 0) {
        int dev = 0, cus = 0, per_cu = 0;
        if (n_in != 18 || in_sizes[0] != MTOK * DM || out_size != MTOK * DM || ws_size < WS_END) {
            fprintf(stderr, "kernel_launch: unexpected shapes / workspace (n_in %d, ws %zu < %zu?)\n", n_in, ws_size, (size_t)WS_END); grid = -1; return; }
        (void)hipGetDevice(&dev);
        (void)hipDeviceGetAttribute(&cus, hipDeviceAttributeMultiprocessorCount, dev);
        (void)hipFuncSetAttribute((const void*)mk_fwd, hipFuncAttributeMaxDynamicSharedMemorySize, LDS_BYTES);
        (void)hipOccupancyMaxActiveBlocksPerMultiprocessor(&per_cu, (const void*)mk_fwd, NWAVES * 64, LDS_BYTES);
        (void)hipGetLastError();
        grid = cus;
        if (per_cu < 1) fprintf(stderr, "kernel_launch: occupancy query says %d blocks per CU\n", per_cu);
    }
    if (grid < 0) return;
    (void)hipMemsetAsync((char*)d_ws + WS_CTL, 0, CTL_ZERO_BYTES, stream);
    Args a{};
    for (int i = 0; i < 18; ++i) a.in[i] = d_in[i];
    a.out = (float*)d_out; a.ws = (unsigned char*)d_ws;
#ifdef MK_SPLIT
    for (int ph = 0; ph < N_PHASES; ++ph) {
        if (ph == 1 || ph == 2) continue;
        a.ph_lo = (ph == 3) ? 1 : ph; a.ph_hi = ph + 1;
        void* kargs[] = {&a};
        hipError_t e = hipLaunchCooperativeKernel((const void*)mk_fwd, dim3(grid), dim3(NWAVES * 64), kargs, LDS_BYTES, stream);
        if (e != hipSuccess) { fprintf(stderr, "cooperative launch failed: %s (grid %d)\n", hipGetErrorString(e), grid); break; }
    }
#else
    a.ph_lo = 0; a.ph_hi = N_PHASES;
    void* kargs[] = {&a};
    hipError_t e = hipLaunchCooperativeKernel((const void*)mk_fwd, dim3(grid), dim3(NWAVES * 64), kargs, LDS_BYTES, stream);
    if (e != hipSuccess) fprintf(stderr, "cooperative launch failed: %s (grid %d)\n", hipGetErrorString(e), grid);
#endif
}
```

Baseline: 3.460 ms.

## Use direct global-to-LDS triple-buffered attention loads and regroup dilated attention units

```diff
diff --git a/kernel.hip b/kernel.hip
--- a/kernel.hip
+++ b/kernel.hip
@@ -342,20 +342,21 @@
 using u32x4  = __attribute__((ext_vector_type(4))) unsigned;
 #define SBAR() __builtin_amdgcn_sched_barrier(0)
 __device__ __forceinline__ int crow(int r, int hi) { return (r & 3) + 8 * (r >> 2) + 4 * hi; }
-__device__ __forceinline__ unsigned cvtpk(float lo, float hi) { unsigned r; asm volatile("v_cvt_pk_bf16_f32 %0, %1, %2" : "=v"(r) : "v"(lo), "v"(hi)); return r; }
+typedef float f32x2_t __attribute__((ext_vector_type(2))); typedef __bf16 bf16x2_t __attribute__((ext_vector_type(2)));
+__device__ __forceinline__ unsigned cvtpk(float lo, float hi) { f32x2_t v = {lo, hi}; bf16x2_t b = __builtin_convertvector(v, bf16x2_t); return __builtin_bit_cast(unsigned, b); }
 __device__ __forceinline__ unsigned short f2bf(float f) { unsigned u = __builtin_bit_cast(unsigned, f); return (unsigned short)((u + 0x7fffu + ((u >> 16) & 1u)) >> 16); }
 __device__ __forceinline__ int ka_off(int row, int c) { return row * 128 + ((c ^ ((row >> 1) & 7)) << 4); }
 __device__ __forceinline__ int kb_off(int row, int c) { return row * 64 + ((c ^ ((row >> 2) & 3)) << 4); }
 template <int NCB> __device__ __forceinline__ int v_st(int k, int c) { const int kk = (k & ~0xC) | ((k & 4) << 1) | ((k & 8) >> 1); return ((kk >> 3) * NCB + (c >> 5)) * 512 + ((kk & 7) * 32 + (c & 31)) * 2; }
 __device__ __forceinline__ int v_rd_base(int lane) { return ((lane & 3) << 3) | (((lane >> 2) & 3) << 6) | (((lane >> 4) & 1) << 5) | (((lane >> 5) & 1) << 8); }
 template <int NCB> constexpr int v_rd_off(int d0, int ks, int half) { return d0 * 512 + ks * (2 * NCB * 512) + half * (NCB * 512); }
+typedef short v4i16_t __attribute__((ext_vector_type(4)));
 template <int OFF> __device__ __forceinline__ s16x4 tr_read(unsigned vb) {
-    s16x4 r; asm volatile("ds_read_b64_tr_b16 %0, %1 offset:%2" : "=&v"(r) : "v"(vb), "i"(OFF) : "memory"); return r;
+    return __builtin_bit_cast(s16x4, __builtin_amdgcn_ds_read_tr16_b64_v4i16((LAS v4i16_t*)(uintptr_t)(vb + OFF)));
 }
 template <int D0, int NCB> __device__ __forceinline__ void pv_one(f32x16& od, unsigned vb, bf16x8 pa0, bf16x8 pa1, bf16x8 pa2, bf16x8 pa3) {
     const s16x4 l0 = tr_read<v_rd_off<NCB>(D0, 0, 0)>(vb), h0 = tr_read<v_rd_off<NCB>(D0, 0, 1)>(vb), l1 = tr_read<v_rd_off<NCB>(D0, 1, 0)>(vb), h1 = tr_read<v_rd_off<NCB>(D0, 1, 1)>(vb);
     const s16x4 l2 = tr_read<v_rd_off<NCB>(D0, 2, 0)>(vb), h2 = tr_read<v_rd_off<NCB>(D0, 2, 1)>(vb), l3 = tr_read<v_rd_off<NCB>(D0, 3, 0)>(vb), h3 = tr_read<v_rd_off<NCB>(D0, 3, 1)>(vb);
-    asm volatile("s_waitcnt lgkmcnt(0)" ::: "memory"); SBAR();
 #define ATT_PK(L, H) (bf16x8){L[0], L[1], L[2], L[3], H[0], H[1], H[2], H[3]}
     od = __builtin_amdgcn_mfma_f32_32x32x16_bf16(pa0, ATT_PK(l0, h0), od, 0, 0, 0);
     od = __builtin_amdgcn_mfma_f32_32x32x16_bf16(pa1, ATT_PK(l1, h1), od, 0, 0, 0);
@@ -379,9 +380,9 @@
 }
 __device__ __forceinline__ void partialSM(f32x16& p0, f32x16& p1, float& m_reg, float& alpha) {
     const float pmax = rowmax32(p0, p1);
-    float mn;
-    if (__builtin_expect(__all(pmax - m_reg <= THR), 1)) { mn = m_reg; alpha = 1.f; }
-    else { mn = fmaxf(m_reg, pmax); alpha = __builtin_amdgcn_exp2f(m_reg - mn); m_reg = mn; }
+    const bool keep = __all(pmax - m_reg <= THR);
+    const float mn = keep ? m_reg : fmaxf(m_reg, pmax);
+    alpha = __builtin_amdgcn_exp2f(m_reg - mn); m_reg = mn;
 #pragma unroll
     for (int r = 0; r < 16; ++r) { p0[r] -= mn; p1[r] -= mn; }
 #pragma unroll
@@ -417,15 +418,18 @@
         p1 = __builtin_amdgcn_mfma_f32_32x32x16_bf16(b1, qr[NA + d0], p1, 0, 0, 0); }
 }
 template <int DQKA, int DQKB, int DV> struct PassLay {
-    static constexpr int VB = 64 * DV * 2, KAB = 64 * DQKA * 2, KBB = 64 * DQKB * 2, BUF = VB + KAB + KBB, WS_OFF = 2 * BUF, TOTAL = 2 * BUF + NWAVES * 256;
+    static constexpr int KAS = 64 * DQKA * 2, KBS = 64 * DQKB * 2, VS = 64 * DV * 2;
+    static constexpr int KA_OFF = 0, KB_OFF = 3 * KAS, V_OFF = KB_OFF + 3 * KBS, WS_OFF = V_OFF + 3 * VS, TOTAL = WS_OFF + NWAVES * 256;
 };
+#define ATT_WAIT_BAR(N) asm volatile("s_waitcnt vmcnt(" #N ") lgkmcnt(0)\n\ts_barrier" ::: "memory")
 template <int DQKA, int DQKB, int DV>
 __device__ __forceinline__ void attn_pass(const bf16_t* __restrict__ Qrow, const bf16_t* __restrict__ KA, int ldka, const bf16_t* __restrict__ KB, int ldkb,
                                           const bf16_t* __restrict__ V, int ldv, int NT, LAS unsigned char* lds, f32x16 (&o)[DV / 32], float& l_out) {
     constexpr int NA = DQKA / 16, NB = DQKB / 16, NCB = DV / 32, NVC = DV / 64;
+    static_assert(DQKA == 64 && (DQKB == 0 || DQKB == 32) && (DV == 64 || DV == 128), "shapes");
     using L = PassLay<DQKA, DQKB, DV>;
     int tid_ = threadIdx.x; asm volatile("" : "+v"(tid_));
-    const int tid = tid_, wid = tid >> 6, lane = tid & 63, r32 = lane & 31, hi = lane >> 5;
+    const int tid = tid_, wid = __builtin_amdgcn_readfirstlane(tid >> 6), lane = tid & 63, r32 = lane & 31, hi = lane >> 5;
     LAS float* al_l = (LAS float*)(lds + L::WS_OFF) + wid * 64 + 32;
     float m_reg = -1e30f, l_reg = 0.f;
 #pragma unroll
@@ -433,59 +437,70 @@
     bf16x8 qr[NA + NB];
 #pragma unroll
     for (int d0 = 0; d0 < NA + NB; ++d0) qr[d0] = *(const bf16x8*)(Qrow + d0 * 16 + hi * 8);
-    const int vr0 = (NVC == 2) ? (tid >> 4) : (tid >> 3), vc = (NVC == 2) ? ((tid & 15) * 8) : ((tid & 7) * 8);
-    const int vst0 = v_st<NCB>(vr0, vc), vst1 = v_st<NCB>(32 + vr0, vc);
-    const int kar = tid >> 3, kac = tid & 7, kast = ka_off(kar, kac);
-    const int kbr = (tid >> 2) & 63, kbc = tid & 3, kbst = kb_off(kbr, kbc);
-    const bool kbon = (NB > 0) && (tid < 256);
-    const unsigned vb0 = (unsigned)(uintptr_t)lds + (unsigned)v_rd_base(lane);
-    struct Slot { bf16x8 v0, v1, ka, kb; } sS;
-#define ATT_SLOAD(s, k0) do { (s).v0 = *(const bf16x8*)(V + (size_t)((k0) + vr0) * ldv + vc); \
-        if (NVC == 2) (s).v1 = *(const bf16x8*)(V + (size_t)((k0) + 32 + vr0) * ldv + vc); \
-        (s).ka = *(const bf16x8*)(KA + (size_t)((k0) + kar) * ldka + kac * 8); \
-        if (kbon) (s).kb = *(const bf16x8*)(KB + (size_t)((k0) + kbr) * ldkb + kbc * 8); } while (0)
-#define ATT_SWRITE(b, s) do { *(LAS bf16x8*)(lds + (b) * L::BUF + vst0) = (s).v0; \
-        if (NVC == 2) *(LAS bf16x8*)(lds + (b) * L::BUF + vst1) = (s).v1; \
-        *(LAS bf16x8*)(lds + (b) * L::BUF + L::VB + kast) = (s).ka; \
-        if (kbon) *(LAS bf16x8*)(lds + (b) * L::BUF + L::VB + L::KAB + kbst) = (s).kb; } while (0)
+    const int kar = 8 * wid + (lane >> 3);
+    const bf16_t* kasrc = KA + (size_t)kar * ldka + (((lane & 7) ^ ((kar >> 1) & 7)) << 3);
+    const int kbr = 16 * (wid & 3) + (lane >> 2);
+    const bf16_t* kbsrc = KB + (size_t)kbr * ldkb + (((lane & 3) ^ ((kbr >> 2) & 3)) << 3);
+    const bool kbon = (NB > 0) && (wid < 4);
+    const bf16_t* vsrc[NVC];
+#pragma unroll
+    for (int j = 0; j < NVC; ++j) { const int p = NVC * wid + j, s = 2 * p + (lane >> 5), kg = s / NCB, cb = s % NCB, kk = kg * 8 + ((lane & 31) >> 2);
+        const int k = (kk & ~0xC) | ((kk & 4) << 1) | ((kk & 8) >> 1);
+        vsrc[j] = V + (size_t)k * ldv + cb * 32 + (lane & 3) * 8; }
+    const size_t kastep = (size_t)64 * ldka, kbstep = (size_t)64 * ldkb, vstep = (size_t)64 * ldv;
+#define ATT_DMA_K(t, slot) do { __builtin_amdgcn_global_load_lds((const unsigned*)(kasrc + (size_t)(t) * kastep), (LAS unsigned*)(lds + L::KA_OFF + (slot) * L::KAS + wid * 1024), 16, 0, 0); \
+        if (kbon) __builtin_amdgcn_global_load_lds((const unsigned*)(kbsrc + (size_t)(t) * kbstep), (LAS unsigned*)(lds + L::KB_OFF + (slot) * L::KBS + (wid & 3) * 1024), 16, 0, 0); } while (0)
+#define ATT_DMA_V(t, slot) do { _Pragma("unroll") for (int j_ = 0; j_ < NVC; ++j_) \
+        __builtin_amdgcn_global_load_lds((const unsigned*)(vsrc[j_] + (size_t)(t) * vstep), (LAS unsigned*)(lds + L::V_OFF + (slot) * L::VS + (NVC * wid + j_) * 1024), 16, 0, 0); } while (0)
+#define ATT_WAIT_STEADY() do { if (NB > 0) { if (wid < 4) { if (NVC == 2) ATT_WAIT_BAR(4); else ATT_WAIT_BAR(3); } else { if (NVC == 2) ATT_WAIT_BAR(3); else ATT_WAIT_BAR(2); } } \
+        else { if (NVC == 2) ATT_WAIT_BAR(3); else ATT_WAIT_BAR(2); } } while (0)
+#define ATT_SGB_QK() do { _Pragma("unroll") for (int i_ = 0; i_ < 2 * (NA + NB); ++i_) { __builtin_amdgcn_sched_group_barrier(0x100, 2, 0); __builtin_amdgcn_sched_group_barrier(0x008, 1, 0); __builtin_amdgcn_sched_group_barrier(0x002, (NA + NB == 4) ? 11 : 8, 0); } } while (0)
+#define ATT_SGB_PV() do { _Pragma("unroll") for (int i_ = 0; i_ < 4 * NCB; ++i_) { __builtin_amdgcn_sched_group_barrier(0x100, 2, 0); __builtin_amdgcn_sched_group_barrier(0x008, 1, 0); __builtin_amdgcn_sched_group_barrier(0x002, (NCB == 4) ? 5 : 10, 0); } } while (0)
 #define ATT_RESC(a) do { if (__any((a) < 1.f)) { if (hi == 0) al_l[r32] = (a); asm volatile("s_waitcnt lgkmcnt(0)" ::: "memory"); \
         _Pragma("unroll") for (int d = 0; d < DV / 32; ++d) _Pragma("unroll") for (int r = 0; r < 16; ++r) o[d][r] *= al_l[crow(r, hi)]; } } while (0)
-#define ATT_K0A (lds + L::VB)
-#define ATT_K0B (lds + L::VB + L::KAB)
-#define ATT_K1A (lds + L::BUF + L::VB)
-#define ATT_K1B (lds + L::BUF + L::VB + L::KAB)
+    const unsigned vbase = (unsigned)(uintptr_t)lds + (unsigned)L::V_OFF + (unsigned)v_rd_base(lane);
     f32x16 pA0, pA1, pB0, pB1; float alA, alB; bf16x8 pa0, pa1, pa2, pa3;
-    __syncthreads();
-    ATT_SLOAD(sS, 0); ATT_SWRITE(0, sS); ATT_SLOAD(sS, 64); __syncthreads();
-    qkt<NA, NB>(pA0, pA1, ATT_K0A, ATT_K0B, qr, r32, hi); partialSM(pA0, pA1, m_reg, alA);
-    ATT_SWRITE(1, sS); if (2 < NT) ATT_SLOAD(sS, 128);
-    __syncthreads();
-    for (int j = 1; j + 1 < NT; j += 2) {
-        SBAR(); qkt<NA, NB>(pB0, pB1, ATT_K1A, ATT_K1B, qr, r32, hi);
+    asm volatile("s_waitcnt vmcnt(0) lgkmcnt(0)\n\ts_barrier" ::: "memory");
+    ATT_DMA_K(0, 0); ATT_DMA_K(1, 1); ATT_DMA_V(0, 0);
+    ATT_DMA_K(2, 2); ATT_DMA_V(1, 1);
+    ATT_WAIT_BAR(0);
+    int ks = 0, vs = 0;
+    qkt<NA, NB>(pA0, pA1, lds + L::KA_OFF, lds + L::KB_OFF, qr, r32, hi); partialSM(pA0, pA1, m_reg, alA);
+    asm volatile("s_waitcnt lgkmcnt(0)\n\ts_barrier" ::: "memory");
+    ks = 1; vs = 0;
+    for (int t = 1; t + 1 < NT; t += 2) {
+        { const int kn = ks == 0 ? 2 : ks - 1, vn = vs >= 1 ? vs - 1 : 2;
+          ATT_DMA_K(t + 2 < NT ? t + 2 : NT - 1, kn); ATT_DMA_V(t + 1, vn); }
+        SBAR(); qkt<NA, NB>(pB0, pB1, lds + L::KA_OFF + ks * L::KAS, lds + L::KB_OFF + ks * L::KBS, qr, r32, hi);
         finishSM(pA0, pA1, alA, l_reg, pa0, pa1, pa2, pa3); SBAR();
-        pv_all<NCB>(o, vb0, pa0, pa1, pa2, pa3); partialSM(pB0, pB1, m_reg, alB);
-        __syncthreads(); ATT_SWRITE(0, sS); ATT_SLOAD(sS, (j + 2) * 64);
-        ATT_RESC(alB); __syncthreads();
-        SBAR(); qkt<NA, NB>(pA0, pA1, ATT_K0A, ATT_K0B, qr, r32, hi);
+        pv_all<NCB>(o, vbase + vs * L::VS, pa0, pa1, pa2, pa3); partialSM(pB0, pB1, m_reg, alB);
+        ATT_RESC(alB);
+        ATT_WAIT_STEADY();
+        ks = ks == 2 ? 0 : ks + 1; vs = vs == 2 ? 0 : vs + 1;
+        { const int kn = ks == 0 ? 2 : ks - 1, vn = vs >= 1 ? vs - 1 : 2;
+          ATT_DMA_K(t + 3 < NT ? t + 3 : NT - 1, kn); ATT_DMA_V(t + 2 < NT ? t + 2 : NT - 1, vn); }
+        SBAR(); qkt<NA, NB>(pA0, pA1, lds + L::KA_OFF + ks * L::KAS, lds + L::KB_OFF + ks * L::KBS, qr, r32, hi);
         finishSM(pB0, pB1, alB, l_reg, pa0, pa1, pa2, pa3); SBAR();
-        pv_all<NCB>(o, vb0 + L::BUF, pa0, pa1, pa2, pa3); partialSM(pA0, pA1, m_reg, alA);
-        __syncthreads(); ATT_SWRITE(1, sS); if (j + 3 < NT) ATT_SLOAD(sS, (j + 3) * 64);
-        ATT_RESC(alA); __syncthreads();
-    }
-    SBAR(); qkt<NA, NB>(pB0, pB1, ATT_K1A, ATT_K1B, qr, r32, hi);
+        pv_all<NCB>(o, vbase + vs * L::VS, pa0, pa1, pa2, pa3); partialSM(pA0, pA1, m_reg, alA);
+        ATT_RESC(alA);
+        ATT_WAIT_STEADY();
+        ks = ks == 2 ? 0 : ks + 1; vs = vs == 2 ? 0 : vs + 1;
+    }
+    asm volatile("s_waitcnt vmcnt(0)\n\ts_barrier" ::: "memory");
+    SBAR(); qkt<NA, NB>(pB0, pB1, lds + L::KA_OFF + ks * L::KAS, lds + L::KB_OFF + ks * L::KBS, qr, r32, hi);
     finishSM(pA0, pA1, alA, l_reg, pa0, pa1, pa2, pa3); SBAR();
-    pv_all<NCB>(o, vb0, pa0, pa1, pa2, pa3); partialSM(pB0, pB1, m_reg, alB);
+    pv_all<NCB>(o, vbase + vs * L::VS, pa0, pa1, pa2, pa3); partialSM(pB0, pB1, m_reg, alB);
     ATT_RESC(alB);
+    vs = vs == 2 ? 0 : vs + 1;
     finishSM(pB0, pB1, alB, l_reg, pa0, pa1, pa2, pa3); SBAR();
-    pv_all<NCB>(o, vb0 + L::BUF, pa0, pa1, pa2, pa3);
+    pv_all<NCB>(o, vbase + vs * L::VS, pa0, pa1, pa2, pa3);
     l_out = l_reg;
-#undef ATT_SLOAD
-#undef ATT_SWRITE
+#undef ATT_DMA_K
+#undef ATT_DMA_V
+#undef ATT_WAIT_STEADY
 #undef ATT_RESC
-#undef ATT_K0A
-#undef ATT_K0B
-#undef ATT_K1A
-#undef ATT_K1B
+#undef ATT_SGB_QK
+#undef ATT_SGB_PV
 }
 __device__ __forceinline__ void row_recip(float l_reg, LAS float* ws, int r32, int hi, float (&rli)[16]) {
     if (hi == 0) ws[r32] = l_reg;
@@ -517,7 +532,7 @@
 struct Args { const void* in[18]; float* out; unsigned char* ws; int ph_lo, ph_hi; };
 struct Frame {
     LAS unsigned char* lds;
-    int tid, lane, wave, vcu, G;
+    int tid, lane, wave, vcu, G, abl;
     const __attribute__((address_space(4))) Args* a;
 #define FIN(name, i, T) __device__ __forceinline__ const T* name() const { return (const T*)a->in[i]; }
     FIN(x, 0, float) FIN(mem, 1, float) FIN(pos, 2, int) FIN(gains, 3, float) FIN(w_in, 4, float) FIN(w_out, 5, float) FIN(dlam, 6, float) FIN(subln, 7, float)
@@ -612,47 +627,49 @@
 #pragma unroll
         for (int d = 0; d < 2; ++d) dst[d * 32] = f2bf(o[d][r] * rli[r]); }
 }
-__device__ __forceinline__ void dil_tile(int ti, int a, int r4, int& kb0, int& stride, int& lim, int& cls) {
-    if (ti < 3) { const int t = (ti == 0) ? 1 : (ti == 1 ? 0 : 2); kb0 = 128 * a - 256 + 256 * t + r4; stride = 4; lim = 256; cls = -1; }
-    else if (ti < 7) { const int t = ti - 3; kb0 = 128 * a - 64 + 64 * t; stride = 1; lim = 64; cls = -1; }
-    else { const int c = (ti - 7) / 3, t = (ti - 7) % 3; kb0 = 128 * a - 1024 + 1024 * t + 4 * c + r4; stride = 16; lim = 1024; cls = c; }
+constexpr int DIL_NT = 15;
+__device__ __forceinline__ void dil_tile(int ti, int a, int r8, int& kb0, int& stride, int& lim, int& cls) {
+    if (ti < 3) { const int t = (ti == 0) ? 1 : (ti == 1 ? 0 : 2); kb0 = 256 * a - 256 + 256 * t + (r8 & 3); stride = 4; lim = 256; cls = -1; }
+    else if (ti < 9) { const int t = ti - 3; kb0 = 256 * a - 64 + 64 * t; stride = 1; lim = 64; cls = -1; }
+    else { const int c = (ti - 9) / 3, t = (ti - 9) % 3; kb0 = 256 * a - 1024 + 1024 * t + 8 * c + r8; stride = 16; lim = 1024; cls = c; }
 }
 __device__ __forceinline__ int clampi(int v, int lo, int hi) { return v < lo ? lo : (v > hi ? hi : v); }
-#define DIL_LOADK(KF, ti_) do { int kb0_, st_, lim_, cls_; dil_tile((ti_) < 19 ? (ti_) : 18, a, r4, kb0_, st_, lim_, cls_); \
+#define DIL_LOADK(KF, ti_) do { int kb0_, st_, lim_, cls_; dil_tile((ti_) < DIL_NT ? (ti_) : DIL_NT - 1, a, r8, kb0_, st_, lim_, cls_); \
         const bf16_t* kp0_ = base + (size_t)clampi(kb0_ + st_ * r32, 0, SEQ - 1) * QKV_LD + 1792 + h * 64 + hi * 8; \
         const bf16_t* kp1_ = base + (size_t)clampi(kb0_ + st_ * (32 + r32), 0, SEQ - 1) * QKV_LD + 1792 + h * 64 + hi * 8; \
         _Pragma("unroll") for (int d0 = 0; d0 < 4; ++d0) { KF[d0] = *(const bf16x8*)(kp0_ + d0 * 16); KF[4 + d0] = *(const bf16x8*)(kp1_ + d0 * 16); } } while (0)
-#define DIL_STEP(KF, KN, ti_) do { int kb0, stride, lim, cls; dil_tile((ti_), a, r4, kb0, stride, lim, cls); \
+#define DIL_STEP(KF, KN, ti_) do { int kb0, stride, lim, cls; dil_tile((ti_), a, r8, kb0, stride, lim, cls); \
         DIL_LOADK(KN, (ti_) + 1); \
         if (!(kb0 + 63 * stride < 0 || kb0 >= SEQ)) { \
         bf16x8 VF[8]; \
         _Pragma("unroll") for (int i = 0; i < 8; ++i) VF[i] = *(const bf16x8*)(base + (size_t)clampi(kb0 + stride * (8 * i + (lane >> 3)), 0, SEQ - 1) * QKV_LD + 2048 + h * 64 + (lane & 7) * 8); \
         f32x16 p0 = f32x16{}, p1 = f32x16{}; \
         _Pragma("unroll") for (int d0 = 0; d0 < 4; ++d0) { p0 = __builtin_amdgcn_mfma_f32_32x32x16_bf16(KF[d0], qr[d0], p0, 0, 0, 0); p1 = __builtin_amdgcn_mfma_f32_32x32x16_bf16(KF[4 + d0], qr[d0], p1, 0, 0, 0); } \
-        const bool clsok = (cls < 0) || ((r32 & 3) == cls); \
-        _Pragma("unroll") for (int r = 0; r < 16; ++r) { \
-            const int kpa = kb0 + stride * crow(r, hi), kpb = kpa + 32 * stride; const int da = kpa - pq, db = kpb - pq; \
-            const bool va = clsok && kpa >= 0 && kpa < SEQ && da <= lim && da >= -lim; const bool vbb = clsok && kpb >= 0 && kpb < SEQ && db <= lim && db >= -lim; \
-            p0[r] = va ? p0[r] : -1e30f; p1[r] = vbb ? p1[r] : -1e30f; } \
+        const bool clsok = (cls < 0) || ((r32 & 1) == cls); \
+        const int lo = clsok ? (pq - lim < 0 ? 0 : pq - lim) : 0x40000000; const int hib = (pq + lim > SEQ - 1) ? SEQ - 1 : pq + lim; \
+        const unsigned range = clsok ? (unsigned)(hib - lo) : 0u; \
+        unsigned eb = (unsigned)(kb0 + 4 * hi * stride - lo); const unsigned s32_ = 32u * (unsigned)stride; \
+        _Pragma("unroll") for (int r = 0; r < 16; ++r) { const unsigned ea = eb + (unsigned)stride * (unsigned)((r & 3) + 8 * (r >> 2)); \
+            p0[r] = (ea <= range) ? p0[r] : -1e30f; p1[r] = (ea + s32_ <= range) ? p1[r] : -1e30f; } \
         const float pmax = rowmax32(p0, p1); const float mn = fmaxf(m_reg, pmax), alpha = __builtin_amdgcn_exp2f(m_reg - mn); m_reg = mn; \
         float ps = 0.f; \
         _Pragma("unroll") for (int r = 0; r < 16; ++r) { p0[r] = __builtin_amdgcn_exp2f(p0[r] - mn); p1[r] = __builtin_amdgcn_exp2f(p1[r] - mn); ps += p0[r] + p1[r]; } \
         { auto rr = __builtin_amdgcn_permlane32_swap(__float_as_uint(ps), __float_as_uint(ps), false, false); ps = __uint_as_float(rr[0]) + __uint_as_float(rr[1]); } \
         l_reg = l_reg * alpha + ps; \
-        if (hi == 0) ws[32 + r32] = alpha; \
         bf16x8 pa0, pa1, pa2, pa3; ATT_PK4(p0, 0, pa0); ATT_PK4(p0, 8, pa1); ATT_PK4(p1, 0, pa2); ATT_PK4(p1, 8, pa3); \
         _Pragma("unroll") for (int i = 0; i < 8; ++i) *(LAS bf16x8*)(vl + v_st<2>(8 * i + (lane >> 3), (lane & 7) * 8)) = VF[i]; \
+        if (__any(alpha < 1.f)) { if (hi == 0) ws[32 + r32] = alpha; asm volatile("s_waitcnt lgkmcnt(0)" ::: "memory"); \
+            _Pragma("unroll") for (int d = 0; d < 2; ++d) _Pragma("unroll") for (int r = 0; r < 16; ++r) o[d][r] *= ws[32 + crow(r, hi)]; } \
         asm volatile("s_waitcnt lgkmcnt(0)" ::: "memory"); \
-        _Pragma("unroll") for (int d = 0; d < 2; ++d) _Pragma("unroll") for (int r = 0; r < 16; ++r) o[d][r] *= ws[32 + crow(r, hi)]; \
         pv_all<2>(o, vb, pa0, pa1, pa2, pa3); } } while (0)
-__device__ __forceinline__ void dil_unit(const Frame& F, int b, int h, int r4, int a) {
+__device__ __forceinline__ void dil_unit(const Frame& F, int b, int h, int r8, int a) {
     using namespace att;
     const int wid = F.wave, lane = F.lane, r32 = lane & 31, hi = lane >> 5;
     LAS unsigned char* vl = F.lds + wid * 8192;
     LAS float* ws = (LAS float*)(F.lds + 65536) + wid * 64;
     const unsigned vb = (unsigned)(uintptr_t)vl + (unsigned)v_rd_base(lane);
     const bf16_t* base = F.QKV() + (size_t)(b * SEQ) * QKV_LD;
-    const int pq = 128 * a + 4 * r32 + r4;
+    const int pq = 256 * a + 8 * r32 + r8;
     bf16x8 qr[4];
 #pragma unroll
     for (int d0 = 0; d0 < 4; ++d0) qr[d0] = *(const bf16x8*)(base + (size_t)pq * QKV_LD + 1536 + h * 64 + d0 * 16 + hi * 8);
@@ -660,15 +677,15 @@
     bf16x8 kA[8], kB[8];
     DIL_LOADK(kA, 0);
 #pragma unroll 1
-    for (int ti = 0; ti < 19; ti += 2) {
+    for (int ti = 0; ti < DIL_NT; ti += 2) {
         DIL_STEP(kA, kB, ti);
-        if (ti + 1 < 19) DIL_STEP(kB, kA, ti + 1);
+        if (ti + 1 < DIL_NT) DIL_STEP(kB, kA, ti + 1);
     }
     float rli[16];
     row_recip(l_reg, ws, r32, hi, rli);
-    bf16_t* outb = F.MIX() + (size_t)(b * SEQ + 128 * a + 16 * hi + r4) * DM + 512 + h * 64 + r32;
-#pragma unroll
-    for (int r = 0; r < 16; ++r) { bf16_t* dst = outb + (size_t)(4 * ((r & 3) + 8 * (r >> 2))) * DM; asm volatile("" : "+v"(dst));
+    bf16_t* outb = F.MIX() + (size_t)(b * SEQ + 256 * a + 32 * hi + r8) * DM + 512 + h * 64 + r32;
+#pragma unroll
+    for (int r = 0; r < 16; ++r) { bf16_t* dst = outb + (size_t)(8 * ((r & 3) + 8 * (r >> 2))) * DM; asm volatile("" : "+v"(dst));
 #pragma unroll
         for (int d = 0; d < 2; ++d) dst[d * 32] = f2bf(o[d][r] * rli[r]); }
 }
@@ -815,7 +832,7 @@
     Frame F;
     F.lds = (LAS unsigned char*)lds_raw;
     F.tid = threadIdx.x; F.lane = F.tid & 63; F.wave = __builtin_amdgcn_readfirstlane(F.tid >> 6);
-    F.G = gridDim.x; { const int bx = blockIdx.x; F.vcu = (F.G % 8 == 0) ? (bx % 8) * (F.G / 8) + bx / 8 : bx; }
+    F.abl = 0; F.G = gridDim.x; { const int bx = blockIdx.x; F.vcu = (F.G % 8 == 0) ? (bx % 8) * (F.G / 8) + bx / 8 : bx; }
     const __attribute__((address_space(4))) Args* ap = (const __attribute__((address_space(4))) Args*)__builtin_amdgcn_kernarg_segment_ptr();
     F.a = ap;
     unsigned char* ws = F.ws();
@@ -825,6 +842,7 @@
     __syncthreads();
     XcdBarrier bar = xcd_barrier_post((unsigned*)(ws + WS_CTL) + 4096, misc_lds + 8);
 
+    if (args.ph_lo < 0) grid.sync();
     int ph = args.ph_lo, rep = 0;
     while (ph < args.ph_hi) {
         { int t_ = threadIdx.x; asm volatile("" : "+v"(t_)); F.tid = t_; F.lane = t_ & 63; F.wave = __builtin_amdgcn_readfirstlane(t_ >> 6); const __attribute__((address_space(4))) Args* a_ = ap; asm volatile("" : "+s"(a_)); F.a = a_; }
@@ -873,6 +891,10 @@
 #ifndef PROBE_SUB
 #define PROBE_SUB 7
 #endif
+#ifndef PROBE_ABL
+#define PROBE_ABL 0
+#endif
+            F.abl = (rep + 1 < nrep) ? PROBE_ABL : 0;
             const int sub = (rep + 1 < nrep) ? PROBE_SUB : 7;
 #ifndef NO_A
             if (sub & 1) {
@@ -888,7 +910,7 @@
 #ifndef NO_B
             if (sub & 4) {
 #pragma unroll 1
-            for (int i = 0; i < 2; ++i) { const int w = (F.vcu * NWAVES + F.wave) + 2048 * i; dil_unit(F, w >> 8, (w >> 6) & 3, (w >> 4) & 3, w & 15); } }
+            for (int i = 0; i < 2; ++i) { const int w = (F.vcu * NWAVES + F.wave) + 2048 * i; dil_unit(F, w >> 8, (w >> 6) & 3, (w >> 3) & 7, w & 7); } }
 #endif
         } else if (k == 4 || k == 8 || k == 11) {
             const float* g = F.gains() + (size_t)l * 7 * DM + (k == 4 ? 1 : (k == 8 ? 4 : 6)) * DM;
@@ -911,7 +933,7 @@
         }
         if (rep + 1 < nrep) { xcd_barrier(bar); ++rep; continue; }
         if (ph + 1 < args.ph_hi && !(ph == 1 || ph == 2)) {
-            if (ph == 0) { __threadfence(); grid.sync(); } else xcd_barrier(bar);
+            xcd_barrier(bar);
         }
         ++ph; rep = 0;
     }
```

Measured after the change: 3.269 ms. 5.5% less time.
